# Performance work log

Measured on AMD Instinct MI355X. Metric: run time of the kernel, lower is better.

The kernel has to match this reference:

```python
"""Hybrid bidirectional encoder trunk: DEPTH sandwich-normalised residual layers.

Each layer:
  h  = RMSNorm_pre(x)
  z  = h @ W_in                      single combined projection, columns partitioned into
                                     [MLA c_q | MLA c_kv | MLA k_rope | dilated q | dilated k | dilated v |
                                      diff q | diff k | diff v | 3 branch gates]
  A  = multi-head latent attention (low-rank q and kv, decoupled shared rotary key), dense, bidirectional
  B  = dilated sliding-window attention, patterns (128,1),(512,4),(2048,16), keys gathered by stride,
       groups combined with weights proportional to their softmax denominators (+ T5 relative bias)
  C  = differential attention (two softmax maps, learned lambda, per-head RMSNorm) (+ T5 relative bias)
  m  = sum_b sigmoid(g_b(h)) * (branch_b @ W_branch_b)   per-channel gated merge
  x  = x + RMSNorm_post(m @ W_out)
  x  = x + RMSNorm_post2(relu(RMSNorm_pre2(x) @ W_up)^2 @ W_down)
Inputs: x (BATCH, SEQ, D_MODEL) float32, positions (BATCH, SEQ) int32, parameters stacked over DEPTH,
one T5 bias table (32, 20) shared by all layers. Output: (BATCH, SEQ, D_MODEL).
"""
import math
import jax, jax.numpy as jnp
from jax import lax
import numpy as np

D_MODEL = 1024
BATCH = 8
SEQ = 4096
DEPTH = 4

MLA_HEADS = 8
MLA_Q_RANK = 256
MLA_KV_RANK = 128
MLA_NOPE = 64
MLA_ROPE = 32
MLA_V = 64
ROPE_BASE = 10000.0
DIL_PATTERNS = ((128, 1), (512, 4), (2048, 16))
DIL_GROUPS = 3
DIL_HEADS = 4
DIL_QK = 64
DIL_V = 128
DIFF_HEADS = 4
DIFF_QK = 64
DIFF_V = 2 * DIFF_QK
REL_BUCKETS = 32
REL_MAX_DIST = 128
DIL_BIAS_COLS = DIL_GROUPS * DIL_HEADS
N_BIAS = DIL_BIAS_COLS + 2 * DIFF_HEADS
N_BRANCH = 3
BRANCH_W = 512
D_FF = 4 * D_MODEL
Q_BLOCK = 128
EPS = 1e-6
NEG = -1e30

COL_SIZES = (
    MLA_Q_RANK, MLA_KV_RANK, MLA_ROPE,
    DIL_GROUPS * DIL_HEADS * DIL_QK, DIL_GROUPS * DIL_HEADS * DIL_QK, DIL_HEADS * DIL_V,
    2 * DIFF_HEADS * DIFF_QK, 2 * DIFF_HEADS * DIFF_QK, DIFF_HEADS * DIFF_V,
    N_BRANCH * D_MODEL,
)
IN_COLS = sum(COL_SIZES)
COL_SPLITS = tuple(int(v) for v in np.cumsum(COL_SIZES)[:-1])


f32 = jnp.float32


def _rmsnorm(x, g):
    x32 = x.astype(f32)
    y = x32 * lax.rsqrt(jnp.mean(x32 * x32, axis=-1, keepdims=True) + EPS)
    return (y * g.astype(f32)).astype(x.dtype)


def _rope(x, pos):
    half = x.shape[-1] // 2
    inv = ROPE_BASE ** (-jnp.arange(half, dtype=f32) / half)
    ang = pos.astype(f32)[:, :, None] * inv
    cos = jnp.cos(ang)[:, :, None, :]
    sin = jnp.sin(ang)[:, :, None, :]
    x32 = x.astype(f32)
    x1, x2 = x32[..., :half], x32[..., half:]
    return jnp.concatenate([x1 * cos - x2 * sin, x2 * cos + x1 * sin], axis=-1).astype(x.dtype)


def _rel_bucket(rel):
    nb = REL_BUCKETS // 2
    max_exact = nb // 2
    ret = jnp.where(rel > 0, nb, 0)
    n = jnp.abs(rel)
    large = max_exact + (jnp.log(jnp.maximum(n, 1).astype(f32) / max_exact)
                         / math.log(REL_MAX_DIST / max_exact) * (nb - max_exact)).astype(jnp.int32)
    large = jnp.minimum(large, nb - 1)
    return ret + jnp.where(n < max_exact, n, large)


def _to_blocks(x):
    b, s = x.shape[:2]
    x = x.reshape((b, s // Q_BLOCK, Q_BLOCK) + x.shape[2:])
    return jnp.moveaxis(x, 1, 0)


def _from_blocks(y):
    y = jnp.moveaxis(y, 0, 1)
    return y.reshape((y.shape[0], y.shape[1] * y.shape[2]) + y.shape[3:])


def _mla(c_q, c_kv, k_r, pos, w_uq, g_q, w_ukv, g_kv):
    q = jnp.einsum('bsr,rhd->bshd', _rmsnorm(c_q, g_q), w_uq)
    kv = jnp.einsum('bsr,rhd->bshd', _rmsnorm(c_kv, g_kv), w_ukv)
    q = jnp.concatenate([q[..., :MLA_NOPE], _rope(q[..., MLA_NOPE:], pos)], axis=-1)
    k_rope = _rope(k_r[:, :, None, :], pos)
    k = jnp.concatenate([kv[..., :MLA_NOPE],
                         jnp.broadcast_to(k_rope, kv.shape[:3] + (MLA_ROPE,))], axis=-1)
    v = kv[..., MLA_NOPE:]
    scale = (MLA_NOPE + MLA_ROPE) ** -0.5

    def block(qb):
        s = jnp.einsum('bqhd,bkhd->bhqk', qb, k).astype(f32) * scale
        p = jax.nn.softmax(s, axis=-1).astype(v.dtype)
        return jnp.einsum('bhqk,bkhd->bqhd', p, v)

    o = _from_blocks(lax.map(block, _to_blocks(q)))
    return o.reshape(o.shape[:2] + (MLA_HEADS * MLA_V,))


def _dilated_group(q, k, v, tab_g, window, dil):
    b, n_seq, h, _ = q.shape
    half = window // (2 * dil)
    bs = half
    L = n_seq // dil
    nblk = -(-L // bs)
    Lp = nblk * bs

    def strided(x, lo, hi):
        x = jnp.swapaxes(x.reshape((b, L, dil) + x.shape[2:]), 1, 2)
        return jnp.pad(x, ((0, 0), (0, 0), (lo, hi), (0, 0), (0, 0)))

    def bands(x):
        xs = strided(x, bs, Lp - L + bs).reshape((b, dil, nblk + 2, bs) + x.shape[2:])
        return jnp.concatenate([xs[:, :, :-2], xs[:, :, 1:-1], xs[:, :, 2:]], axis=3)

    qs = strided(q, 0, Lp - L).reshape((b, dil, nblk, bs) + q.shape[2:])
    kb = bands(k)
    vb = bands(v)
    qi = jnp.arange(bs)[:, None]
    kj = jnp.arange(3 * bs)[None, :] - bs
    rel = kj - qi
    kidx = jnp.arange(nblk)[:, None, None] * bs + kj[None]
    mask = (jnp.abs(rel) <= half)[None] & (kidx >= 0) & (kidx < L)
    bias = jnp.transpose(tab_g.astype(f32)[_rel_bucket(rel * dil)], (2, 0, 1))
    s = jnp.einsum('brnqhd,brnkhd->brnhqk', qs, kb).astype(f32) * (DIL_QK ** -0.5) + bias
    s = jnp.where(mask[None, None, :, None], s, NEG)
    lse = jax.nn.logsumexp(s, axis=-1)
    p = jnp.exp(s - lse[..., None]).astype(v.dtype)
    o = jnp.einsum('brnhqk,brnkhd->brnqhd', p, vb)

    def unstrided(y):
        y = y.reshape((b, dil, Lp) + y.shape[4:])[:, :, :L]
        return jnp.swapaxes(y, 1, 2).reshape((b, n_seq) + y.shape[3:])

    return unstrided(o), unstrided(jnp.swapaxes(lse, 3, 4)[..., None])[..., 0]


def _dilated(q, k, v, bias_tab):
    outs, lses = [], []
    for g in range(DIL_GROUPS):
        window, dil = DIL_PATTERNS[g]
        o, l = _dilated_group(q[:, :, g], k[:, :, g], v,
                              bias_tab[:, g * DIL_HEADS:(g + 1) * DIL_HEADS], window, dil)
        outs.append(o)
        lses.append(l)
    alpha = jax.nn.softmax(jnp.stack(lses, axis=0), axis=0)
    o = jnp.einsum('gbsh,gbshd->bshd', alpha, jnp.stack(outs, axis=0).astype(f32)).astype(v.dtype)
    return o.reshape(o.shape[:2] + (DIL_HEADS * DIL_V,))


def _diff(q, k, v, pos, bias_tab, lq1, lk1, lq2, lk2, g_sub, layer):
    lam_init = 0.8 - 0.6 * math.exp(-0.3 * layer)
    lam = (jnp.exp(jnp.sum(lq1.astype(f32) * lk1.astype(f32)))
           - jnp.exp(jnp.sum(lq2.astype(f32) * lk2.astype(f32))) + lam_init)
    tab = bias_tab[:, DIL_BIAS_COLS:].astype(f32).reshape(REL_BUCKETS, 2, DIFF_HEADS)
    scale = DIFF_QK ** -0.5

    def block(args):
        qb, pb = args
        s = jnp.einsum('bqmhd,bkmhd->bmhqk', qb, k).astype(f32) * scale
        rel = pos[:, None, :] - pb[:, :, None]
        s = s + jnp.transpose(tab[_rel_bucket(rel)], (0, 3, 4, 1, 2))
        p = jax.nn.softmax(s, axis=-1)
        w = (p[:, 0] - lam * p[:, 1]).astype(v.dtype)
        return jnp.einsum('bhqk,bkhd->bqhd', w, v)

    o = _from_blocks(lax.map(block, (_to_blocks(q), _to_blocks(pos))))
    o = (_rmsnorm(o, g_sub).astype(f32) * (1.0 - lam_init)).astype(v.dtype)
    return o.reshape(o.shape[:2] + (DIFF_HEADS * DIFF_V,))


def setup_inputs(seed: int = 0) -> dict:
    key = jax.random.key(seed)
    ks = jax.random.split(key, 24)

    def nrm(k, shape, scale):
        return jax.random.normal(k, shape, dtype=f32) * scale

    def gain(k, shape):
        return 1.0 + 0.05 * jax.random.normal(k, shape, dtype=f32)

    positions = jnp.broadcast_to(jnp.arange(SEQ, dtype=jnp.int32)[None, :], (BATCH, SEQ))
    return {
        'x': nrm(ks[0], (BATCH, SEQ, D_MODEL), 1.0),
        'positions': positions,
        'rel_bias': nrm(ks[1], (REL_BUCKETS, N_BIAS), 0.3),
        'g_mix_pre': gain(ks[2], (DEPTH, D_MODEL)),
        'w_in': nrm(ks[3], (DEPTH, D_MODEL, IN_COLS), D_MODEL ** -0.5),
        'g_q': gain(ks[4], (DEPTH, MLA_Q_RANK)),
        'w_uq': nrm(ks[5], (DEPTH, MLA_Q_RANK, MLA_HEADS, MLA_NOPE + MLA_ROPE), MLA_Q_RANK ** -0.5),
        'g_kv': gain(ks[6], (DEPTH, MLA_KV_RANK)),
        'w_ukv': nrm(ks[7], (DEPTH, MLA_KV_RANK, MLA_HEADS, MLA_NOPE + MLA_V), MLA_KV_RANK ** -0.5),
        'lam_q1': nrm(ks[8], (DEPTH, DIFF_QK), 0.1),
        'lam_k1': nrm(ks[9], (DEPTH, DIFF_QK), 0.1),
        'lam_q2': nrm(ks[10], (DEPTH, DIFF_QK), 0.1),
        'lam_k2': nrm(ks[11], (DEPTH, DIFF_QK), 0.1),
        'g_diff_sub': gain(ks[12], (DEPTH, DIFF_V)),
        'w_branch': nrm(ks[13], (DEPTH, N_BRANCH, BRANCH_W, D_MODEL), BRANCH_W ** -0.5),
        'w_out': nrm(ks[14], (DEPTH, D_MODEL, D_MODEL), D_MODEL ** -0.5),
        'g_mix_post': gain(ks[15], (DEPTH, D_MODEL)),
        'g_mlp_pre': gain(ks[16], (DEPTH, D_MODEL)),
        'w_up': nrm(ks[17], (DEPTH, D_MODEL, D_FF), D_MODEL ** -0.5),
        'w_down': nrm(ks[18], (DEPTH, D_FF, D_MODEL), D_FF ** -0.5),
        'g_mlp_post': gain(ks[19], (DEPTH, D_MODEL)),
    }


def reference(x, positions, rel_bias, g_mix_pre, w_in, g_q, w_uq, g_kv, w_ukv,
              lam_q1, lam_k1, lam_q2, lam_k2, g_diff_sub, w_branch, w_out, g_mix_post,
              g_mlp_pre, w_up, w_down, g_mlp_post):
    b, s, _ = x.shape
    for l in range(DEPTH):
        h = _rmsnorm(x, g_mix_pre[l])
        z = h @ w_in[l]
        (c_q, c_kv, k_r, dq, dk, dv, fq, fk, fv, gz) = jnp.split(z, COL_SPLITS, axis=-1)
        o_a = _mla(c_q, c_kv, k_r, positions, w_uq[l], g_q[l], w_ukv[l], g_kv[l])
        o_b = _dilated(dq.reshape(b, s, DIL_GROUPS, DIL_HEADS, DIL_QK),
                       dk.reshape(b, s, DIL_GROUPS, DIL_HEADS, DIL_QK),
                       dv.reshape(b, s, DIL_HEADS, DIL_V), rel_bias)
        o_c = _diff(fq.reshape(b, s, 2, DIFF_HEADS, DIFF_QK),
                    fk.reshape(b, s, 2, DIFF_HEADS, DIFF_QK),
                    fv.reshape(b, s, DIFF_HEADS, DIFF_V), positions, rel_bias,
                    lam_q1[l], lam_k1[l], lam_q2[l], lam_k2[l], g_diff_sub[l], l)
        gates = jax.nn.sigmoid(gz.astype(f32)).astype(x.dtype).reshape(b, s, N_BRANCH, D_MODEL)
        merged = (gates[:, :, 0] * (o_a @ w_branch[l, 0])
                  + gates[:, :, 1] * (o_b @ w_branch[l, 1])
                  + gates[:, :, 2] * (o_c @ w_branch[l, 2]))
        x = x + _rmsnorm(merged @ w_out[l], g_mix_post[l])
        h2 = _rmsnorm(x, g_mlp_pre[l])
        f = jnp.square(jax.nn.relu(h2 @ w_up[l])) @ w_down[l]
        x = x + _rmsnorm(f, g_mlp_post[l])
    return x
```

## Files before the change

kernel.hip:

```cpp
#include <hip/hip_runtime.h>
#include <hip/hip_cooperative_groups.h>
#include <cstdio>
#include <cstdint>
#include <cmath>
namespace cg = cooperative_groups;

#define LAS __attribute__((address_space(3)))
typedef float f32x2 __attribute__((ext_vector_type(2)));
typedef float f32x16 __attribute__((ext_vector_type(16)));
typedef unsigned u32x2 __attribute__((ext_vector_type(2)));
typedef short s16x4 __attribute__((ext_vector_type(4)));
typedef __bf16 bf16x2_t __attribute__((ext_vector_type(2)));
__device__ __forceinline__ unsigned pk2(float lo, float hi) { f32x2 v = {lo, hi}; bf16x2_t b = __builtin_convertvector(v, bf16x2_t); return __builtin_bit_cast(unsigned, b); }
__device__ __forceinline__ float bflo(unsigned w) { return __uint_as_float(w << 16); }
__device__ __forceinline__ float bfhi(unsigned w) { return __uint_as_float(w & 0xffff0000u); }
__device__ __forceinline__ float wave_sum(float v) {
#pragma unroll
    for (int o = 1; o < 64; o <<= 1) v += __shfl_xor(v, o);
    return v;
}

constexpr int DM = 1024, SEQ = 4096, BATCH = 8, DEPTH = 4, MALL = BATCH * SEQ, CB = 4, MC = CB * SEQ, NCHUNK = 2;
constexpr int NZ = 7168, FF = 4096, INC = 7072;
constexpr float EPS = 1e-6f, LOG2E = 1.4426950408889634f;
constexpr size_t MiB = 1u << 20;
constexpr size_t WS_SSQ = 1 * MiB, WS_SSKV = 1 * MiB + 512 * 1024, WS_SSY = 2 * MiB, WS_LSE = 3 * MiB, WS_TMM = 3 * MiB + 800 * 1024;
constexpr size_t WS_ROPE = 4 * MiB;
constexpr size_t WS_WIN = 8 * MiB, WS_WUQ = 22 * MiB, WS_WUKV = 22 * MiB + 512 * 1024, WS_WBR = 23 * MiB, WS_WOUT = 26 * MiB, WS_WUP = 28 * MiB, WS_WDN = 36 * MiB;
constexpr size_t WS_XN = 44 * MiB;
constexpr size_t WS_G = 108 * MiB;
constexpr size_t WS_CQ = 204 * MiB, WS_CKV = 212 * MiB, WS_KR = 216 * MiB;
constexpr size_t WS_DQ = 218 * MiB, WS_DK = 242 * MiB, WS_DV = 266 * MiB, WS_FQ = 282 * MiB, WS_FK = 298 * MiB, WS_FV = 314 * MiB;
constexpr size_t WS_Q = 330 * MiB, WS_KV = 354 * MiB;
constexpr size_t WS_OA = 386 * MiB;
constexpr size_t WS_PB = 434 * MiB;
constexpr size_t WS_END = 482 * MiB;
constexpr size_t WS_U = 108 * MiB;
constexpr size_t WS_Y = 236 * MiB;
namespace pg8 {
#define PG8_LAS __attribute__((address_space(3)))
typedef unsigned short bf16_t;
typedef short bf16x8 __attribute__((ext_vector_type(8)));
typedef float f32x4 __attribute__((ext_vector_type(4)));
typedef unsigned u32x4 __attribute__((ext_vector_type(4)));
constexpr int BM = 256, BK = 64, HALF = 128, HTB = HALF * BK * 2  , STAGE_BYTES = 8 * HTB, NXCD = 8, WGM = 8;

__host__ __device__ __forceinline__ int lds_byte(int r, int c) { const int st = (r >> 4) * 2 + (c >> 5), rr = r & 15, cc = c & 31, ob = rr * 64 + cc * 2; return st * 1024 + (ob ^ (((ob >> 9) & 1) << 5)); }
__host__ __device__ __forceinline__ void stage_rc(int b, int& R, int& C) { const int st = b / 1024, sb = b % 1024, swz = sb ^ (((sb >> 9) & 1) << 5); R = (st >> 1) * 16 + swz / 64; C = (st & 1) * 32 + (swz % 64) / 2; }
__host__ __device__ __forceinline__ int perm32(int rho) { const int n = rho >> 4, i = rho & 15; return 8 * (i >> 2) + 4 * n + (i & 3); }

struct Unit { int pm, pn; };
struct Gemm { const bf16_t* A; const bf16_t* Bt; int M, N, K, lda, ldb; };

struct StaticOrder {
    int nM, nN, nwg, G, c;
    __host__ __device__ void init(int M, int N, int G_, int c_) { nM = M / BM; nN = N / BM; nwg = nM * nN; G = G_; c = c_; }
    __host__ __device__ bool next(int i, Unit& u) const {
        const long L = (long)i * G + c; if (L >= nwg) return false;
        int wgid = (int)L; { const int q = nwg / NXCD, r = nwg % NXCD, xcd = wgid % NXCD, off = wgid / NXCD; wgid = (xcd < r ? xcd * (q + 1) : r * (q + 1) + (xcd - r) * q) + off; }
        const int nig = WGM * nN, gid = wgid / nig, fm = gid * WGM, gsz = (nM - fm) < WGM ? (nM - fm) : WGM;
        u.pm = fm + ((wgid % nig) % gsz); u.pn = (wgid % nig) / gsz; return true;
    }
    __device__ __forceinline__ void a_ready(const Unit&) const {}
    __device__ __forceinline__ void done(const Unit&) const {}
};


template <class Epi, class Sched, bool ALIGN_EPI = false, bool SP2 = false>
__device__ __forceinline__ void gemm_phase(PG8_LAS unsigned char* lds, const Gemm g, const Sched& S, const Epi& E) {
    int tid = threadIdx.x; asm volatile("" : "+v"(tid));
    const int wid = __builtin_amdgcn_readfirstlane(tid >> 6), lane = tid & 63, wr = wid >> 2, wc = wid & 3, fr = lane & 15, fq = lane >> 4;
    int K = g.K; asm volatile("" : "+s"(K)); const int nt = K / BK;
    unsigned voffA[2], voffB[2];
#pragma unroll
    for (int i = 0; i < 2; ++i) { int R, C; stage_rc(tid * 16 + i * 8192, R, C); const int Rb = Epi::PERM ? ((R & ~31) + perm32(R & 31)) : R;
        voffA[i] = (unsigned)(R * g.lda + C) * 2u; voffB[i] = (unsigned)(Rb * g.ldb + C) * 2u; }
    const size_t kstep = (size_t)(BK * 2);
    const size_t hstepA = (size_t)HALF * g.lda * 2, hstepB = (size_t)HALF * g.ldb * 2;
    const size_t tstepA = 2 * hstepA, tstepB = 2 * hstepB;
    const unsigned ldsw = (unsigned)wid * 1024u;
    const int aoff = lds_byte(wr * 64 + fr, fq * 8), boff = lds_byte(wc * 32 + fr, fq * 8);
#define PG8_SA(b, h) (((b) * 2 + (h)) * HTB)
#define PG8_SB(b, h) ((4 + (b) * 2 + (h)) * HTB)
#define PG8_STAGE(bufoff, gbase, voff) do { _Pragma("unroll") for (int _i = 0; _i < 2; ++_i) \
        __builtin_amdgcn_global_load_lds((const unsigned*)((const char*)(gbase) + (voff)[_i]), (PG8_LAS unsigned*)(lds + (bufoff) + ldsw + _i * 8192), 16, 0, 0); } while (0)
#define PG8_LDA(dst, b, h) do { _Pragma("unroll") for (int m = 0; m < 4; ++m) _Pragma("unroll") for (int k = 0; k < 2; ++k) dst[m][k] = *(const PG8_LAS bf16x8*)(lds + PG8_SA(b, h) + aoff + m * 2048 + k * 1024); } while (0)
#define PG8_LDB(dst, b, h) do { _Pragma("unroll") for (int n = 0; n < 2; ++n) _Pragma("unroll") for (int k = 0; k < 2; ++k) dst[n][k] = *(const PG8_LAS bf16x8*)(lds + PG8_SB(b, h) + boff + n * 2048 + k * 1024); } while (0)
#define PG8_MMA(ai, bj, At, Bt) do { __builtin_amdgcn_s_setprio(1); _Pragma("unroll") for (int m = 0; m < 4; ++m) _Pragma("unroll") for (int n = 0; n < 2; ++n) _Pragma("unroll") for (int k = 0; k < 2; ++k) \
        acc[ai][bj][m][n] = __builtin_amdgcn_mfma_f32_16x16x32_bf16(Bt[n][k], At[m][k], acc[ai][bj][m][n], 0, 0, 0); __builtin_amdgcn_s_setprio(0); } while (0)
#define PG8_WAIT_V(n) asm volatile("s_waitcnt vmcnt(" #n ")" ::: "memory")
#define PG8_WAIT_L(n) asm volatile("s_waitcnt lgkmcnt(" #n ")" ::: "memory")
#define PG8_BAR __builtin_amdgcn_s_barrier()
#define PG8_SCHED __builtin_amdgcn_sched_barrier(0)
    Unit cur, nxt; int ui = 0;
    if (!S.next(0, cur)) return;
    f32x4 acc[2][2][4][2];
#pragma unroll
    for (int a = 0; a < 2; ++a)
#pragma unroll
        for (int b = 0; b < 2; ++b)
#pragma unroll
            for (int m = 0; m < 4; ++m)
#pragma unroll
                for (int n = 0; n < 2; ++n) acc[a][b][m][n] = (f32x4){0.f, 0.f, 0.f, 0.f};
    bf16x8 At[4][2], B0[2][2], B1[2][2];
    const char* cA = (const char*)g.A + (size_t)cur.pm * tstepA; const char* cB = (const char*)g.Bt + (size_t)cur.pn * tstepB;
    S.a_ready(cur);
    if constexpr (SP2) {
        PG8_STAGE(PG8_SB(0, 0), cB, voffB); PG8_STAGE(PG8_SB(0, 1), cB + hstepB, voffB); PG8_STAGE(PG8_SA(0, 0), cA, voffA); PG8_STAGE(PG8_SA(0, 1), cA + hstepA, voffA);
        if (wr == 1) PG8_BAR;
        PG8_WAIT_V(2); PG8_BAR;
        PG8_STAGE(PG8_SB(1, 0), cB + kstep, voffB); PG8_STAGE(PG8_SA(1, 0), cA + kstep, voffA); PG8_STAGE(PG8_SB(1, 1), cB + hstepB + kstep, voffB);
        PG8_WAIT_V(6); PG8_BAR;
    } else {
        PG8_STAGE(PG8_SB(0, 0), cB, voffB); PG8_STAGE(PG8_SA(0, 0), cA, voffA); PG8_STAGE(PG8_SB(0, 1), cB + hstepB, voffB); PG8_STAGE(PG8_SA(0, 1), cA + hstepA, voffA);
        if (wr == 1) PG8_BAR;
        PG8_WAIT_V(4); PG8_BAR;
        PG8_STAGE(PG8_SB(1, 0), cB + kstep, voffB); PG8_STAGE(PG8_SA(1, 0), cA + kstep, voffA); PG8_STAGE(PG8_SB(1, 1), cB + hstepB + kstep, voffB);
        PG8_WAIT_V(6); PG8_BAR;
    }
    for (;;) {
        const bool has_next = S.next(ui + 1, nxt);
        const char* nA = has_next ? (const char*)g.A + (size_t)nxt.pm * tstepA : cA; const char* nB = has_next ? (const char*)g.Bt + (size_t)nxt.pn * tstepB : cB;
        for (int t = 0; t < nt; t += 2) {
            const bool last = (t == nt - 2);
            const char* a1 = cA + (size_t)(t + 1) * kstep;
            const char* a2 = last ? nA : cA + (size_t)(t + 2) * kstep; const char* b2 = last ? nB : cB + (size_t)(t + 2) * kstep;
            const char* a3 = a2 + kstep; const char* b3 = b2 + kstep;
            if (last && has_next) S.a_ready(nxt);
            if constexpr (SP2) {
            PG8_LDB(B0, 0, 0); PG8_LDB(B1, 0, 1); PG8_SCHED; PG8_LDA(At, 0, 0); PG8_STAGE(PG8_SA(1, 1), a1 + hstepA, voffA);
            PG8_WAIT_V(8); PG8_WAIT_L(0); PG8_BAR; PG8_MMA(0, 0, At, B0); PG8_MMA(0, 1, At, B1); PG8_BAR; PG8_SCHED;
            PG8_LDA(At, 0, 1); PG8_STAGE(PG8_SB(0, 0), b2, voffB); PG8_STAGE(PG8_SB(0, 1), b2 + hstepB, voffB); PG8_STAGE(PG8_SA(0, 0), a2, voffA);
            PG8_WAIT_V(8); PG8_WAIT_L(0); PG8_BAR; PG8_MMA(1, 0, At, B0); PG8_MMA(1, 1, At, B1); PG8_BAR; PG8_SCHED;
            PG8_LDB(B0, 1, 0); PG8_LDB(B1, 1, 1); PG8_SCHED; PG8_LDA(At, 1, 0); PG8_STAGE(PG8_SA(0, 1), a2 + hstepA, voffA);
            PG8_WAIT_V(8); PG8_WAIT_L(0); PG8_BAR; PG8_MMA(0, 0, At, B0); PG8_MMA(0, 1, At, B1); PG8_BAR; PG8_SCHED;
            PG8_LDA(At, 1, 1); PG8_STAGE(PG8_SB(1, 0), b3, voffB); PG8_STAGE(PG8_SB(1, 1), b3 + hstepB, voffB); PG8_STAGE(PG8_SA(1, 0), a3, voffA);
            PG8_WAIT_V(8); PG8_WAIT_L(0); PG8_BAR; PG8_MMA(1, 0, At, B0); PG8_MMA(1, 1, At, B1); PG8_BAR; PG8_SCHED;
            } else {
            PG8_LDB(B0, 0, 0); PG8_SCHED; PG8_LDA(At, 0, 0); PG8_STAGE(PG8_SA(1, 1), a1 + hstepA, voffA);
            PG8_WAIT_L(8); PG8_BAR; PG8_WAIT_L(0); PG8_MMA(0, 0, At, B0); PG8_BAR; PG8_SCHED;
            PG8_LDB(B1, 0, 1); PG8_STAGE(PG8_SB(0, 0), b2, voffB);
            PG8_BAR; PG8_WAIT_L(0); PG8_MMA(0, 1, At, B1); PG8_BAR;
            PG8_LDA(At, 0, 1); PG8_STAGE(PG8_SA(0, 0), a2, voffA);
            PG8_BAR; PG8_WAIT_L(0); PG8_MMA(1, 0, At, B0); PG8_BAR; PG8_SCHED;
            PG8_STAGE(PG8_SB(0, 1), b2 + hstepB, voffB);
            PG8_WAIT_V(6); PG8_BAR; PG8_MMA(1, 1, At, B1); PG8_BAR;
            PG8_LDB(B0, 1, 0); PG8_SCHED; PG8_LDA(At, 1, 0); PG8_STAGE(PG8_SA(0, 1), a2 + hstepA, voffA);
            PG8_WAIT_L(8); PG8_BAR; PG8_WAIT_L(0); PG8_MMA(0, 0, At, B0); PG8_BAR; PG8_SCHED;
            PG8_LDB(B1, 1, 1); PG8_STAGE(PG8_SB(1, 0), b3, voffB);
            PG8_BAR; PG8_WAIT_L(0); PG8_MMA(0, 1, At, B1); PG8_BAR;
            PG8_LDA(At, 1, 1); PG8_STAGE(PG8_SA(1, 0), a3, voffA);
            PG8_BAR; PG8_WAIT_L(0); PG8_MMA(1, 0, At, B0); PG8_BAR; PG8_SCHED;
            PG8_STAGE(PG8_SB(1, 1), b3 + hstepB, voffB);
            PG8_WAIT_V(6); PG8_BAR; PG8_MMA(1, 1, At, B1); PG8_BAR;
            }
        }
        if constexpr (ALIGN_EPI) { if (wr == 0) PG8_BAR; }
        if constexpr (!Epi::AFTER_DRAIN) { E(acc, cur, wr, wc, fr, fq); S.done(cur); }
        if (!has_next) break;
#pragma unroll
        for (int a = 0; a < 2; ++a)
#pragma unroll
            for (int b = 0; b < 2; ++b)
#pragma unroll
                for (int m = 0; m < 4; ++m)
#pragma unroll
                    for (int n = 0; n < 2; ++n) acc[a][b][m][n] = (f32x4){0.f, 0.f, 0.f, 0.f};
        cur = nxt; cA = nA; cB = nB; ++ui;
        if constexpr (ALIGN_EPI) { if (wr == 1) PG8_BAR; }
    }
    PG8_WAIT_V(0);
    if constexpr (!ALIGN_EPI) { if (wr == 0) PG8_BAR; }
    PG8_BAR;
    if constexpr (Epi::AFTER_DRAIN) { E.fused(acc, cur, wr, wc, fr, fq, lds, wid, lane); S.done(cur); }
#undef PG8_SA
#undef PG8_SB
#undef PG8_STAGE
#undef PG8_LDA
#undef PG8_LDB
#undef PG8_MMA
#undef PG8_WAIT_V
#undef PG8_WAIT_L
#undef PG8_BAR
#undef PG8_SCHED
}
}

using pg8::bf16_t; using pg8::f32x4; using pg8::u32x4; using pg8::bf16x8;
constexpr float QSCALE_MLA = 0.10206207261596575f * LOG2E;
constexpr float QSCALE_64 = 0.125f * LOG2E;
__device__ __forceinline__ float sigmoidf_fast(float v) { return __builtin_amdgcn_rcpf(1.f + __builtin_amdgcn_exp2f(-v * LOG2E)); }
__device__ __forceinline__ u32x4 pack8(const f32x4 a, const f32x4 b) { u32x4 w; w.x = pk2(a[0], a[1]); w.y = pk2(a[2], a[3]); w.z = pk2(b[0], b[1]); w.w = pk2(b[2], b[3]); return w; }
__device__ __forceinline__ void rope8(f32x4& a, f32x4& b, const f32x4 c, const f32x4 s) {
    f32x4 ra, rb;
    ra[0] = a[0] * c[0] - a[1] * s[0]; ra[1] = a[1] * c[0] + a[0] * s[0];
    ra[2] = a[2] * c[1] - a[3] * s[1]; ra[3] = a[3] * c[1] + a[2] * s[1];
    rb[0] = b[0] * c[2] - b[1] * s[2]; rb[1] = b[1] * c[2] + b[0] * s[2];
    rb[2] = b[2] * c[3] - b[3] * s[3]; rb[3] = b[3] * c[3] + b[2] * s[3];
    a = ra; b = rb;
}

struct EpiZ {
    static constexpr bool PERM = true, AFTER_DRAIN = false;
    unsigned char* ws; const float* rope; int tok0;
    __device__ __forceinline__ void operator()(const f32x4 (&acc)[2][2][4][2], const pg8::Unit& u, int wr, int wc, int fr, int fq) const {
        const int pn = u.pn, row0 = u.pm * 256 + wr * 64 + fr, cl = wc * 32 + 8 * fq;
        if (pn == 12) {
            bf16_t* CQ = (bf16_t*)(ws + WS_CQ); float* SSQ = (float*)(ws + WS_SSQ);
#pragma unroll
            for (int ai = 0; ai < 2; ++ai)
#pragma unroll
                for (int m = 0; m < 4; ++m) { const int r = row0 + ai * 128 + m * 16; float s = 0.f;
#pragma unroll
                    for (int bj = 0; bj < 2; ++bj) { const f32x4 v0 = acc[ai][bj][m][0], v1 = acc[ai][bj][m][1];
                        s += (v0[0] * v0[0] + v0[1] * v0[1]) + (v0[2] * v0[2] + v0[3] * v0[3]) + (v1[0] * v1[0] + v1[1] * v1[1]) + (v1[2] * v1[2] + v1[3] * v1[3]);
                        *(u32x4*)(CQ + (size_t)r * 256 + bj * 128 + cl) = pack8(v0, v1); }
                    s += __shfl_xor(s, 16); s += __shfl_xor(s, 32);
                    if (fq == 0) SSQ[r * 4 + wc] = s; }
        } else if (pn == 13) {
            bf16_t* CKV = (bf16_t*)(ws + WS_CKV); bf16_t* KR = (bf16_t*)(ws + WS_KR); float* SSKV = (float*)(ws + WS_SSKV);
#pragma unroll
            for (int ai = 0; ai < 2; ++ai)
#pragma unroll
                for (int m = 0; m < 4; ++m) { const int r = row0 + ai * 128 + m * 16;
                    const f32x4 v0 = acc[ai][0][m][0], v1 = acc[ai][0][m][1];
                    float s = (v0[0] * v0[0] + v0[1] * v0[1]) + (v0[2] * v0[2] + v0[3] * v0[3]) + (v1[0] * v1[0] + v1[1] * v1[1]) + (v1[2] * v1[2] + v1[3] * v1[3]);
                    *(u32x4*)(CKV + (size_t)r * 128 + cl) = pack8(v0, v1);
                    s += __shfl_xor(s, 16); s += __shfl_xor(s, 32);
                    if (fq == 0) SSKV[r * 4 + wc] = s;
                    if (wc == 0) { f32x4 a = acc[ai][1][m][0], b = acc[ai][1][m][1];
                        const float* rp = rope + (size_t)(tok0 + r) * 32 + 4 * fq;
                        rope8(a, b, *(const f32x4*)rp, *(const f32x4*)(rp + 16));
                        *(u32x4*)(KR + (size_t)r * 32 + 8 * fq) = pack8(a, b); }
                    asm volatile("" ::: "memory"); }
        } else {
            bf16_t* base; int ldc, col; float sc = 1.f; const bool sig = pn < 12;
            if (pn < 12) { base = (bf16_t*)(ws + WS_G); ldc = 3072; col = pn * 256; }
            else if (pn < 17) { base = (bf16_t*)(ws + WS_DQ); ldc = 768; col = (pn - 14) * 256; sc = QSCALE_64; }
            else if (pn < 20) { base = (bf16_t*)(ws + WS_DK); ldc = 768; col = (pn - 17) * 256; }
            else if (pn < 22) { base = (bf16_t*)(ws + WS_DV); ldc = 512; col = (pn - 20) * 256; }
            else if (pn < 24) { base = (bf16_t*)(ws + WS_FQ); ldc = 512; col = (pn - 22) * 256; sc = QSCALE_64; }
            else if (pn < 26) { base = (bf16_t*)(ws + WS_FK); ldc = 512; col = (pn - 24) * 256; }
            else { base = (bf16_t*)(ws + WS_FV); ldc = 512; col = (pn - 26) * 256; }
#pragma unroll
            for (int ai = 0; ai < 2; ++ai)
#pragma unroll
                for (int m = 0; m < 4; ++m) { bf16_t* rowp = base + (size_t)(row0 + ai * 128 + m * 16) * ldc + col + cl;
#pragma unroll
                    for (int bj = 0; bj < 2; ++bj) { f32x4 v0 = acc[ai][bj][m][0] * sc, v1 = acc[ai][bj][m][1] * sc;
                        if (sig) {
#pragma unroll
                            for (int e = 0; e < 4; ++e) { v0[e] = sigmoidf_fast(v0[e]); v1[e] = sigmoidf_fast(v1[e]); } }
                        *(u32x4*)(rowp + bj * 128) = pack8(v0, v1); } }
        }
    }
};

struct EpiUpQ {
    static constexpr bool PERM = true, AFTER_DRAIN = false;
    unsigned char* ws; const float* rope; int tok0;
    __device__ __forceinline__ void operator()(const f32x4 (&acc)[2][2][4][2], const pg8::Unit& u, int wr, int wc, int fr, int fq) const {
        bf16_t* Q = (bf16_t*)(ws + WS_Q); const float* SSQ = (const float*)(ws + WS_SSQ);
        const int row0 = u.pm * 256 + wr * 64 + fr, cl = wc * 32 + 8 * fq;
#pragma unroll
        for (int ai = 0; ai < 2; ++ai)
#pragma unroll
            for (int m = 0; m < 4; ++m) { const int r = row0 + ai * 128 + m * 16;
                const f32x4 ss = *(const f32x4*)(SSQ + r * 4);
                const float rs = QSCALE_MLA * __builtin_amdgcn_rsqf(((ss[0] + ss[1]) + (ss[2] + ss[3])) * (1.f / 256.f) + EPS);
#pragma unroll
                for (int bj = 0; bj < 2; ++bj) { f32x4 a = acc[ai][bj][m][0] * rs, b = acc[ai][bj][m][1] * rs;
                    const int slab = u.pn * 8 + bj * 4 + wc;
                    if (slab % 3 == 2) { const float* rp = rope + (size_t)(tok0 + r) * 32 + 4 * fq; rope8(a, b, *(const f32x4*)rp, *(const f32x4*)(rp + 16)); }
                    *(u32x4*)(Q + (size_t)r * 768 + u.pn * 256 + bj * 128 + cl) = pack8(a, b); }
                asm volatile("" ::: "memory"); }
    }
};
struct EpiUpKV {
    static constexpr bool PERM = true, AFTER_DRAIN = false;
    unsigned char* ws;
    __device__ __forceinline__ void operator()(const f32x4 (&acc)[2][2][4][2], const pg8::Unit& u, int wr, int wc, int fr, int fq) const {
        bf16_t* KV = (bf16_t*)(ws + WS_KV); const float* SS = (const float*)(ws + WS_SSKV);
        const int row0 = u.pm * 256 + wr * 64 + fr, cl = wc * 32 + 8 * fq;
#pragma unroll
        for (int ai = 0; ai < 2; ++ai)
#pragma unroll
            for (int m = 0; m < 4; ++m) { const int r = row0 + ai * 128 + m * 16;
                const f32x4 ss = *(const f32x4*)(SS + r * 4);
                const float rs = __builtin_amdgcn_rsqf(((ss[0] + ss[1]) + (ss[2] + ss[3])) * (1.f / 128.f) + EPS);
#pragma unroll
                for (int bj = 0; bj < 2; ++bj) *(u32x4*)(KV + (size_t)r * 1024 + u.pn * 256 + bj * 128 + cl) = pack8(acc[ai][bj][m][0] * rs, acc[ai][bj][m][1] * rs);
                asm volatile("" ::: "memory"); }
    }
};
struct EpiMerge {
    static constexpr bool PERM = true, AFTER_DRAIN = false;
    unsigned char* ws; bf16_t* MG;
    __device__ __forceinline__ void operator()(const f32x4 (&acc)[2][2][4][2], const pg8::Unit& u, int wr, int wc, int fr, int fq) const {
        const bf16_t* G = (const bf16_t*)(ws + WS_G); float* T = (float*)(ws + WS_Y);
        const int b = u.pm >> 6, pml = u.pm & 63, pnl = u.pn & 3;
        const int row0 = pml * 256 + wr * 64 + fr, col0 = pnl * 256 + wc * 32 + 8 * fq;
#pragma unroll
        for (int ai = 0; ai < 2; ++ai)
#pragma unroll
            for (int m = 0; m < 4; ++m) { const int r = row0 + ai * 128 + m * 16;
#pragma unroll
                for (int bj = 0; bj < 2; ++bj) { const int c = col0 + bj * 128;
                    const u32x4 gw = *(const u32x4*)(G + (size_t)r * 3072 + b * 1024 + c);
                    f32x4 g0 = {bflo(gw.x), bfhi(gw.x), bflo(gw.y), bfhi(gw.y)}, g1 = {bflo(gw.z), bfhi(gw.z), bflo(gw.w), bfhi(gw.w)};
                    f32x4 v0 = acc[ai][bj][m][0] * g0, v1 = acc[ai][bj][m][1] * g1;
                    float* tp = T + (size_t)r * 1024 + c;
                    if (b > 0) { v0 += *(const f32x4*)tp; v1 += *(const f32x4*)(tp + 4); }
                    if (b < 2) { *(f32x4*)tp = v0; *(f32x4*)(tp + 4) = v1; }
                    else *(u32x4*)(MG + (size_t)r * 1024 + c) = pack8(v0, v1); }
                asm volatile("" ::: "memory"); }
    }
};
struct EpiF32 {
    static constexpr bool PERM = false, AFTER_DRAIN = false;
    unsigned char* ws;
    __device__ __forceinline__ void operator()(const f32x4 (&acc)[2][2][4][2], const pg8::Unit& u, int wr, int wc, int fr, int fq) const {
        float* Y = (float*)(ws + WS_Y); float* SS = (float*)(ws + WS_SSY);
        const int row0 = u.pm * 256 + wr * 64 + fr, col0 = u.pn * 256 + wc * 32 + 4 * fq;
#pragma unroll
        for (int ai = 0; ai < 2; ++ai)
#pragma unroll
            for (int m = 0; m < 4; ++m) { const int r = row0 + ai * 128 + m * 16; float s = 0.f;
#pragma unroll
                for (int bj = 0; bj < 2; ++bj)
#pragma unroll
                    for (int n = 0; n < 2; ++n) { const f32x4 v = acc[ai][bj][m][n]; s += (v[0] * v[0] + v[1] * v[1]) + (v[2] * v[2] + v[3] * v[3]);
                        *(f32x4*)(Y + (size_t)r * 1024 + col0 + bj * 128 + n * 16) = v; }
                s += __shfl_xor(s, 16); s += __shfl_xor(s, 32);
                if (fq == 0) SS[r * 16 + u.pn * 4 + wc] = s; }
    }
};
struct EpiUp {
    static constexpr bool PERM = true, AFTER_DRAIN = false;
    unsigned char* ws;
    __device__ __forceinline__ void operator()(const f32x4 (&acc)[2][2][4][2], const pg8::Unit& u, int wr, int wc, int fr, int fq) const {
        bf16_t* U = (bf16_t*)(ws + WS_U);
        const int row0 = u.pm * 256 + wr * 64 + fr, col0 = u.pn * 256 + wc * 32 + 8 * fq;
#pragma unroll
        for (int ai = 0; ai < 2; ++ai)
#pragma unroll
            for (int m = 0; m < 4; ++m) { bf16_t* rowp = U + (size_t)(row0 + ai * 128 + m * 16) * FF + col0;
#pragma unroll
                for (int bj = 0; bj < 2; ++bj) { f32x4 v0 = acc[ai][bj][m][0], v1 = acc[ai][bj][m][1];
#pragma unroll
                    for (int e = 0; e < 4; ++e) { const float a = fmaxf(v0[e], 0.f), b = fmaxf(v1[e], 0.f); v0[e] = a * a; v1[e] = b * b; }
                    *(u32x4*)(rowp + bj * 128) = pack8(v0, v1); } }
    }
};
struct MergeOrder {
    int G, c;
    __device__ bool next(int i, pg8::Unit& u) const { const int tile = c + G * (i / 3), b = i % 3; if (tile >= 256) return false; u.pm = b * 64 + (tile >> 2); u.pn = b * 4 + (tile & 3); return true; }
    __device__ __forceinline__ void a_ready(const pg8::Unit&) const {}
    __device__ __forceinline__ void done(const pg8::Unit&) const {}
};

struct AUnit {
    const bf16_t* q; long qs; const bf16_t* k; long ks; const bf16_t* k2; long k2s; const bf16_t* v; long vs;
    bf16_t* o; long os; float* lse; long lses;
    const int* posq; const int* posk; const int* tmm;
    int t0, t1, tq0, dil, bcol;
};
__device__ __forceinline__ int t5_bucket(int rel) {
    const int n = rel < 0 ? -rel : rel;
    const int b = n < 8 ? n : n < 12 ? 8 : n < 16 ? 9 : n < 23 ? 10 : n < 32 ? 11 : n < 46 ? 12 : n < 64 ? 13 : n < 91 ? 14 : 15;
    return b + (rel > 0 ? 16 : 0);
}
__device__ __forceinline__ int crow(int r, int hi) { return (r & 3) + 8 * (r >> 2) + 4 * hi; }
__device__ __forceinline__ int clamp128(int v) { return (v < -128 ? -128 : (v > 128 ? 128 : v)) + 128; }
typedef short v4i16_t __attribute__((ext_vector_type(4)));
__device__ __forceinline__ s16x4 vtr(const LAS unsigned char* p) { return __builtin_bit_cast(s16x4, __builtin_amdgcn_ds_read_tr16_b64_v4i16((LAS v4i16_t*)p)); }
__device__ __forceinline__ float max3f(float a, float b, float c) { float r; asm("v_max3_f32 %0, %1, %2, %3" : "=v"(r) : "v"(a), "v"(b), "v"(c)); return r; }
__device__ __forceinline__ float xhalf_max(float m) { auto rr = __builtin_amdgcn_permlane32_swap(__float_as_uint(m), __float_as_uint(m), false, false); return fmaxf(__uint_as_float(rr[0]), __uint_as_float(rr[1])); }
__device__ __forceinline__ float xhalf_sum(float m) { auto rr = __builtin_amdgcn_permlane32_swap(__float_as_uint(m), __float_as_uint(m), false, false); return __uint_as_float(rr[0]) + __uint_as_float(rr[1]); }

template <int MODE>
__device__ __forceinline__ void attn_unit(LAS unsigned char* lds, const AUnit& U, const float* __restrict__ rel_bias) {
    constexpr int DQK = MODE == 0 ? 96 : 64, DV = MODE == 0 ? 64 : 128;
    constexpr int KP = DQK * 2 + 16, VP = MODE == 0 ? 192 : 320;
    constexpr int KCPR = DQK / 8, VCPR = DV / 8, NKC = 64 * KCPR, NVC = 64 * VCPR, NS = DQK / 16, NB = DV / 32;
    constexpr int KBUF = 64 * 208, VBUF = 64 * 320, K_OFF = 0, V_OFF = 2 * KBUF, BT_OFF = V_OFF + 2 * VBUF;
    int tid = threadIdx.x; asm volatile("" : "+v"(tid));
    const int lane = tid & 63, wid = __builtin_amdgcn_readfirstlane(tid >> 6), q = lane & 31, hi = lane >> 5;
    LAS float* btab = (LAS float*)(lds + BT_OFF);
    if (MODE != 0) { for (int i = tid; i < 257; i += 512) btab[i] = LOG2E * rel_bias[t5_bucket(i - 128) * 20 + U.bcol]; }
    const bf16_t* src[3]; int dst[3];
    { const int row = tid >> 3, cc = tid & 7;
      src[0] = U.k + (long)row * U.ks + cc * 8 + (long)U.t0 * 64 * U.ks; dst[0] = K_OFF + row * KP + cc * 16;
      if (MODE == 0) {
          src[1] = U.v + (long)row * U.vs + cc * 8 + (long)U.t0 * 64 * U.vs; dst[1] = V_OFF + row * VP + cc * 16;
          const int r2 = (tid & 255) >> 2, c2 = tid & 3;
          src[2] = U.k2 + (long)r2 * U.k2s + c2 * 8 + (long)U.t0 * 64 * U.k2s; dst[2] = K_OFF + r2 * KP + 128 + c2 * 16;
      } else {
#pragma unroll
          for (int s = 1; s < 3; ++s) { const int c2 = tid + 512 * (s - 1), r2 = c2 >> 4, c3 = c2 & 15;
              src[s] = U.v + (long)r2 * U.vs + c3 * 8 + (long)U.t0 * 64 * U.vs; dst[s] = V_OFF + r2 * VP + c3 * 16; }
      } }
    const long step0 = 64 * U.ks, step1 = MODE == 0 ? 64 * U.vs : 64 * U.vs, step2 = MODE == 0 ? 64 * U.k2s : 64 * U.vs;
    const bool s2ok = MODE != 0 || tid < 256;
    const bf16_t* qrow = U.q + (long)(wid * 32 + q) * U.qs;
    bf16x8 qf[NS];
#pragma unroll
    for (int s = 0; s < NS; ++s) qf[s] = *(const bf16x8*)(qrow + 16 * s + 8 * hi);
    int pq = 0, qmin = 0, qmax = 0;
    if (MODE == 1) { pq = U.posq[wid * 32 + q]; qmin = pq; qmax = pq;
#pragma unroll
        for (int o = 1; o < 32; o <<= 1) { qmin = min(qmin, __shfl_xor(qmin, o)); qmax = max(qmax, __shfl_xor(qmax, o)); } }
    const int tq = U.tq0 + wid * 32 + q;
    const int wt0 = (U.tq0 >> 6) + (wid >> 1) - 1, wt1 = wt0 + 2;
    constexpr float THR = 8.f;
    float m_ref = 0.f, l_run = 0.f; bool first = true;
    f32x16 negm;
#pragma unroll
    for (int r = 0; r < 16; ++r) negm[r] = 0.f;
    f32x16 O[NB];
#pragma unroll
    for (int b = 0; b < NB; ++b)
#pragma unroll
        for (int r = 0; r < 16; ++r) O[b][r] = 0.f;
    u32x4 st[3];
    st[0] = *(const u32x4*)src[0]; st[1] = *(const u32x4*)src[1]; st[2] = *(const u32x4*)src[2]; src[0] += step0; src[1] += step1; src[2] += step2;
    *(LAS u32x4*)(lds + dst[0]) = st[0]; *(LAS u32x4*)(lds + dst[1]) = st[1]; if (s2ok) *(LAS u32x4*)(lds + dst[2]) = st[2];
    __syncthreads();
    for (int t = U.t0; t < U.t1; ++t) {
        const int buf = (t - U.t0) & 1;
        const bool more = t + 1 < U.t1;
        if (more) { st[0] = *(const u32x4*)src[0]; st[1] = *(const u32x4*)src[1]; st[2] = *(const u32x4*)src[2]; src[0] += step0; src[1] += step1; src[2] += step2; }
        if (MODE != 2 || (t >= wt0 && t <= wt1)) {
            const LAS unsigned char* kb = lds + K_OFF + buf * KBUF + q * KP + hi * 16;
            f32x16 p0, p1;
            { bf16x8 ka[NS], kc[NS];
#pragma unroll
              for (int s = 0; s < NS; ++s) { ka[s] = *(const LAS bf16x8*)(kb + s * 32); kc[s] = *(const LAS bf16x8*)(kb + 32 * KP + s * 32); }
              p0 = __builtin_amdgcn_mfma_f32_32x32x16_bf16(ka[0], qf[0], negm, 0, 0, 0);
              p1 = __builtin_amdgcn_mfma_f32_32x32x16_bf16(kc[0], qf[0], negm, 0, 0, 0);
#pragma unroll
              for (int s = 1; s < NS; ++s) {
                p0 = __builtin_amdgcn_mfma_f32_32x32x16_bf16(ka[s], qf[s], p0, 0, 0, 0);
                p1 = __builtin_amdgcn_mfma_f32_32x32x16_bf16(kc[s], qf[s], p1, 0, 0, 0); } }
            if (MODE == 0) asm volatile("s_nop 15\n\ts_nop 7" : "+v"(p0), "+v"(p1));
            const LAS unsigned char* vb = lds + V_OFF + buf * VBUF + (4 * hi + ((lane & 15) >> 2)) * VP + ((lane >> 4) & 1) * 32 + (lane & 3) * 8;
            s16x4 vlo[NB], vhi[NB];
#pragma unroll
            for (int b = 0; b < NB; ++b) { vlo[b] = vtr(vb + b * 64); vhi[b] = vtr(vb + 8 * VP + b * 64); }
            if (MODE == 1) {
                const int kmin = __builtin_amdgcn_readfirstlane(U.tmm[2 * t]), kmax = __builtin_amdgcn_readfirstlane(U.tmm[2 * t + 1]);
                if (kmin - qmax >= 128) { const float c = btab[256];
#pragma unroll
                    for (int r = 0; r < 16; ++r) { p0[r] += c; p1[r] += c; } }
                else if (kmax - qmin <= -128) { const float c = btab[0];
#pragma unroll
                    for (int r = 0; r < 16; ++r) { p0[r] += c; p1[r] += c; } }
                else { const int pk = U.posk[64 * t + lane];
#pragma unroll
                    for (int r = 0; r < 16; ++r) { const int kv = crow(r, hi); const int a = __shfl(pk, kv), b = __shfl(pk, kv + 32);
                        p0[r] += btab[clamp128(a - pq)]; p1[r] += btab[clamp128(b - pq)]; } }
            }
            if (MODE == 2) {
#pragma unroll
                for (int r = 0; r < 16; ++r) { const int rel0 = 64 * t + crow(r, hi) - tq, rel1 = rel0 + 32;
                    const float b0 = btab[clamp128(rel0 * U.dil)], b1 = btab[clamp128(rel1 * U.dil)];
                    p0[r] = (rel0 >= -64 && rel0 <= 64) ? p0[r] + b0 : -INFINITY;
                    p1[r] = (rel1 >= -64 && rel1 <= 64) ? p1[r] + b1 : -INFINITY; }
            }
            float mx;
            { float a = max3f(p0[0], p0[1], p1[0]), b = max3f(p0[2], p0[3], p1[1]); a = max3f(a, p1[2], p1[3]);
#pragma unroll
              for (int r = 4; r < 16; r += 4) { a = max3f(a, p0[r], p0[r + 1]); b = max3f(b, p0[r + 2], p0[r + 3]); a = max3f(a, p1[r], p1[r + 1]); b = max3f(b, p1[r + 2], p1[r + 3]); }
              mx = xhalf_max(fmaxf(a, b)); }
            if (first || __any(mx > THR)) {
                float dl = first ? (mx > -1e30f ? mx : 0.f) : fmaxf(mx, 0.f);
                first = false;
                m_ref += dl;
#pragma unroll
                for (int r = 0; r < 16; ++r) { p0[r] -= dl; p1[r] -= dl; negm[r] = -m_ref; }
                const float f = __builtin_amdgcn_exp2f(-dl);
                l_run *= f;
#pragma unroll
                for (int b = 0; b < NB; ++b)
#pragma unroll
                    for (int r = 0; r < 16; ++r) O[b][r] *= f;
            }
            float ls0 = 0.f, ls1 = 0.f;
#pragma unroll
            for (int r = 0; r < 16; ++r) { p0[r] = __builtin_amdgcn_exp2f(p0[r]); p1[r] = __builtin_amdgcn_exp2f(p1[r]); }
#pragma unroll
            for (int r = 0; r < 16; r += 4) { ls0 += p0[r]; ls1 += p1[r]; ls0 += p0[r + 1]; ls1 += p1[r + 1]; ls0 += p0[r + 2]; ls1 += p1[r + 2]; ls0 += p0[r + 3]; ls1 += p1[r + 3]; asm volatile("" : "+v"(ls0), "+v"(ls1)); }
            l_run += ls0 + ls1;
            bf16x8 pw[4];
            { u32x4 w;
              w.x = pk2(p0[0], p0[1]); w.y = pk2(p0[2], p0[3]); w.z = pk2(p0[4], p0[5]); w.w = pk2(p0[6], p0[7]); pw[0] = __builtin_bit_cast(bf16x8, w);
              w.x = pk2(p0[8], p0[9]); w.y = pk2(p0[10], p0[11]); w.z = pk2(p0[12], p0[13]); w.w = pk2(p0[14], p0[15]); pw[1] = __builtin_bit_cast(bf16x8, w);
              w.x = pk2(p1[0], p1[1]); w.y = pk2(p1[2], p1[3]); w.z = pk2(p1[4], p1[5]); w.w = pk2(p1[6], p1[7]); pw[2] = __builtin_bit_cast(bf16x8, w);
              w.x = pk2(p1[8], p1[9]); w.y = pk2(p1[10], p1[11]); w.z = pk2(p1[12], p1[13]); w.w = pk2(p1[14], p1[15]); pw[3] = __builtin_bit_cast(bf16x8, w); }
#pragma unroll
            for (int ks = 0; ks < 4; ++ks) {
                s16x4 nlo[NB], nhi[NB];
                if (ks < 3) {
#pragma unroll
                    for (int b = 0; b < NB; ++b) { nlo[b] = vtr(vb + (ks + 1) * 16 * VP + b * 64); nhi[b] = vtr(vb + ((ks + 1) * 16 + 8) * VP + b * 64); } }
#pragma unroll
                for (int b = 0; b < NB; ++b) { const bf16x8 vf = {vlo[b][0], vlo[b][1], vlo[b][2], vlo[b][3], vhi[b][0], vhi[b][1], vhi[b][2], vhi[b][3]};
                    O[b] = __builtin_amdgcn_mfma_f32_32x32x16_bf16(vf, pw[ks], O[b], 0, 0, 0); }
                if (ks < 3) {
#pragma unroll
                    for (int b = 0; b < NB; ++b) { vlo[b] = nlo[b]; vhi[b] = nhi[b]; } }
            }
        }
        if (more) { const int kb1 = (buf ^ 1) * KBUF, vb1 = (buf ^ 1) * VBUF;
            *(LAS u32x4*)(lds + dst[0] + kb1) = st[0]; *(LAS u32x4*)(lds + dst[1] + vb1) = st[1];
            if (s2ok) *(LAS u32x4*)(lds + dst[2] + (MODE == 0 ? kb1 : vb1)) = st[2]; }
        __syncthreads();
    }
    const float m_run = m_ref;
    const float l_tot = xhalf_sum(l_run), inv = 1.f / l_tot;
    bf16_t* orow = U.o + (long)(wid * 32 + q) * U.os;
#pragma unroll
    for (int b = 0; b < NB; ++b)
#pragma unroll
        for (int g4 = 0; g4 < 4; ++g4) { u32x2 w; w.x = pk2(O[b][4 * g4] * inv, O[b][4 * g4 + 1] * inv); w.y = pk2(O[b][4 * g4 + 2] * inv, O[b][4 * g4 + 3] * inv);
            *(u32x2*)(orow + 32 * b + 8 * g4 + 4 * hi) = w; }
    if (MODE == 2) { if (hi == 0) U.lse[(long)(wid * 32 + q) * U.lses] = m_run + log2f(l_tot); }
}

struct Params { const float* in[21]; float* out; unsigned char* ws; double inv[16]; float lam_init[4]; int ph_lo, ph_hi; };
enum { I_X = 0, I_POS, I_RELB, I_GMIXPRE, I_WIN, I_GQ, I_WUQ, I_GKV, I_WUKV, I_LQ1, I_LK1, I_LQ2, I_LK2, I_GDIFF, I_WBR, I_WOUT, I_GMIXPOST, I_GMLPPRE, I_WUP, I_WDN, I_GMLPPOST };
constexpr int LDS_BYTES = 147456;

__device__ __forceinline__ void transpose_item(const float* __restrict__ W, int ldw, int srccol0, bool inter, const float* __restrict__ kscale, bf16_t* WT, int K, int drow0, int k0, LAS float* scr, int lane) {
    const int c = lane & 31, sc = inter ? ((c & 1) * 16 + (c >> 1)) : c;
#pragma unroll 8
    for (int i = 0; i < 32; ++i) { const int kk = 2 * i + (lane >> 5); float v = 0.f;
        if (srccol0 >= 0) { v = W[(size_t)(k0 + kk) * ldw + srccol0 + sc]; if (kscale) v *= kscale[k0 + kk]; }
        scr[kk * 33 + c] = v; }
    asm volatile("s_waitcnt lgkmcnt(0)" ::: "memory");
    const int ch = lane & 7;
#pragma unroll
    for (int j = 0; j < 4; ++j) { const int n = (lane >> 3) + 8 * j; const LAS float* s = scr + (8 * ch) * 33 + n;
        u32x4 o; o.x = pk2(s[0 * 33], s[1 * 33]); o.y = pk2(s[2 * 33], s[3 * 33]); o.z = pk2(s[4 * 33], s[5 * 33]); o.w = pk2(s[6 * 33], s[7 * 33]);
        *(u32x4*)(WT + (size_t)(drow0 + n) * K + k0 + 8 * ch) = o; }
    asm volatile("s_waitcnt lgkmcnt(0)" ::: "memory");
}
__device__ __forceinline__ void convert_layer(const Params& p, int l, LAS unsigned char* lds, int gw, int NGW, int wave, int lane) {
    LAS float* scr = (LAS float*)(lds + wave * 16384);
    unsigned char* ws = p.ws;
    constexpr int I_IN = 16 * 224, I_UQ = 4 * 24, I_UKV = 2 * 32, I_BR = 3 * 8 * 32, I_OUT = 16 * 32, I_UP = 16 * 128, I_DN = 64 * 32;
    constexpr int NIT = I_IN + I_UQ + I_UKV + I_BR + I_OUT + I_UP + I_DN;
    for (int it = gw; it < NIT; it += NGW) {
        int r = it;
        if (r < I_IN) { const int kb = r / 224, nb = r % 224, n = nb * 32; int sc; bool inter = false;
            if (n < 3072) sc = 4000 + n; else if (n < 3328) sc = n - 3072; else if (n < 3456) sc = 256 + (n - 3328); else if (n < 3488) { sc = 384; inter = true; } else if (n < 3584) sc = -1; else sc = n - 3168;
            transpose_item(p.in[I_WIN] + (size_t)l * DM * INC, INC, sc, inter, nullptr, (bf16_t*)(ws + WS_WIN), DM, n, kb * 64, scr, lane); continue; }
        r -= I_IN;
        if (r < I_UQ) { const int kb = r / 24, nb = r % 24;
            transpose_item(p.in[I_WUQ] + (size_t)l * 256 * 768, 768, nb * 32, (nb % 3) == 2, p.in[I_GQ] + l * 256, (bf16_t*)(ws + WS_WUQ), 256, nb * 32, kb * 64, scr, lane); continue; }
        r -= I_UQ;
        if (r < I_UKV) { const int kb = r / 32, nb = r % 32;
            transpose_item(p.in[I_WUKV] + (size_t)l * 128 * 1024, 1024, nb * 32, false, p.in[I_GKV] + l * 128, (bf16_t*)(ws + WS_WUKV), 128, nb * 32, kb * 64, scr, lane); continue; }
        r -= I_UKV;
        if (r < I_BR) { const int b = r / 256, r2 = r % 256, kb = r2 / 32, nb = r2 % 32;
            transpose_item(p.in[I_WBR] + ((size_t)l * 3 + b) * 512 * 1024, 1024, nb * 32, false, nullptr, (bf16_t*)(ws + WS_WBR), 512, b * 1024 + nb * 32, kb * 64, scr, lane); continue; }
        r -= I_BR;
        if (r < I_OUT) { const int kb = r / 32, nb = r % 32;
            transpose_item(p.in[I_WOUT] + (size_t)l * DM * DM, DM, nb * 32, false, nullptr, (bf16_t*)(ws + WS_WOUT), DM, nb * 32, kb * 64, scr, lane); continue; }
        r -= I_OUT;
        if (r < I_UP) { const int kb = r / 128, nb = r % 128;
            transpose_item(p.in[I_WUP] + (size_t)l * DM * FF, FF, nb * 32, false, nullptr, (bf16_t*)(ws + WS_WUP), DM, nb * 32, kb * 64, scr, lane); continue; }
        r -= I_UP;
        { const int kb = r / 32, nb = r % 32;
            transpose_item(p.in[I_WDN] + (size_t)l * FF * DM, DM, nb * 32, false, nullptr, (bf16_t*)(ws + WS_WDN), FF, nb * 32, kb * 64, scr, lane); }
    }
}
__device__ __forceinline__ void norm_row(const float* xsrc, float* xdst, const float* y, const float* ssy, const float* gpost, const float* gpre, bf16_t* xn, int lane) {
    f32x4 v[4];
#pragma unroll
    for (int j = 0; j < 4; ++j) v[j] = *(const f32x4*)(xsrc + 4 * lane + 256 * j);
    if (y) {
        float s = 0.f;
#pragma unroll
        for (int k = 0; k < 16; ++k) s += ssy[k];
        const float rs = 1.f / sqrtf(s * (1.f / 1024.f) + EPS);
#pragma unroll
        for (int j = 0; j < 4; ++j) { const f32x4 yy = *(const f32x4*)(y + 4 * lane + 256 * j), g = *(const f32x4*)(gpost + 4 * lane + 256 * j);
            v[j] += yy * rs * g; *(f32x4*)(xdst + 4 * lane + 256 * j) = v[j]; }
    }
    if (xn) {
        float s2 = 0.f;
#pragma unroll
        for (int j = 0; j < 4; ++j) s2 += (v[j][0] * v[j][0] + v[j][1] * v[j][1]) + (v[j][2] * v[j][2] + v[j][3] * v[j][3]);
        const float rs = 1.f / sqrtf(wave_sum(s2) * (1.f / 1024.f) + EPS);
#pragma unroll
        for (int j = 0; j < 4; ++j) { const f32x4 g = *(const f32x4*)(gpre + 4 * lane + 256 * j); const f32x4 o = v[j] * rs * g;
            u32x2 w; w.x = pk2(o[0], o[1]); w.y = pk2(o[2], o[3]); *(u32x2*)(xn + 4 * lane + 256 * j) = w; }
    }
}


typedef unsigned v4u __attribute__((ext_vector_type(4)));
#define XB_TMO      128
#define XB_XCNT(j)  (256  + 64 * (j))
#define XB_XSUB(j)  (1280 + 64 * (j))
#define XB_XGEN(j)  (2304 + 64 * (j))
#define XB_TOP      3328
#define XB_TOPGEN   3392
#define XCD_BAR_WORDS 3456
#define XB_SPIN_CAP (1u << 18)

__device__ __forceinline__ unsigned xb_ld(unsigned* p)              { return __hip_atomic_load(p, __ATOMIC_RELAXED, __HIP_MEMORY_SCOPE_AGENT); }
__device__ __forceinline__ unsigned xb_add(unsigned* p, unsigned v) { return __hip_atomic_fetch_add(p, v, __ATOMIC_RELAXED, __HIP_MEMORY_SCOPE_AGENT); }
__device__ __forceinline__ unsigned xb_xcc_id() { return (unsigned)__builtin_amdgcn_s_getreg((3 << 11) | 20) & 0xFu; }
#define XB_SPIN(cond, bar) do { unsigned _sp = 0; while (cond) { __builtin_amdgcn_s_sleep(1); \
    if ((++_sp & 255u) == 0u) { if (xb_ld(&(bar)[XB_TMO])) break; if (_sp > XB_SPIN_CAP) { atomicAdd(&(bar)[XB_TMO], 1u); break; } } } } while (0)

struct XcdBarrier {
    unsigned* bar; unsigned x;
    volatile LAS unsigned* st;
};

__device__ __forceinline__ XcdBarrier xcd_barrier_post(unsigned* bar, volatile LAS unsigned* st) {
    XcdBarrier b; b.bar = bar; b.x = xb_xcc_id(); b.st = st;
    if (threadIdx.x == 0) (void)xb_add(&bar[XB_XCNT(b.x)], 1u);
    return b;
}
__device__ __forceinline__ void xcd_barrier_complete(unsigned* bar, unsigned x, unsigned& nloc, unsigned& nx) {
    const unsigned G = gridDim.x * gridDim.y * gridDim.z;
    unsigned sum, cnt, mine, sp = 0u;
    for (;;) {
        sum = 0u; cnt = 0u; mine = 0u;
#pragma unroll
        for (unsigned j = 0; j < 16; ++j) { const unsigned c = xb_ld(&bar[XB_XCNT(j)]); sum += c; cnt += (c > 0u) ? 1u : 0u; mine = (j == x) ? c : mine; }
        if (sum == G) break;
        __builtin_amdgcn_s_sleep(1);
        if ((++sp & 255u) == 0u) { if (xb_ld(&bar[XB_TMO])) break; if (sp > XB_SPIN_CAP) { atomicAdd(&bar[XB_TMO], 1u); break; } }
    }
    nloc = mine > 0u ? mine : 1u; nx = cnt > 0u ? cnt : 1u;
}

__device__ __forceinline__ void xcd_barrier(const XcdBarrier& b) {
    asm volatile("s_waitcnt vmcnt(0)" ::: "memory");
    __syncthreads();
    if (threadIdx.x == 0) {
        unsigned* bar = b.bar;
        __builtin_amdgcn_s_waitcnt(0);
        unsigned nloc = b.st[0], nx = b.st[1];
        if (nloc == 0u) { xcd_barrier_complete(bar, b.x, nloc, nx); b.st[0] = nloc; b.st[1] = nx; }
        const unsigned old = xb_add(&bar[XB_XSUB(b.x)], 1u);
        const unsigned gen = old / nloc;
        if (old + 1u == (gen + 1u) * nloc) {
            __builtin_amdgcn_fence(__ATOMIC_RELEASE, "agent");
            asm volatile("s_waitcnt vmcnt(0)" ::: "memory");
            const unsigned og = xb_add(&bar[XB_TOP], 1u);
            const unsigned tg = og / nx;
            if (og + 1u == (tg + 1u) * nx) xb_add(&bar[XB_TOPGEN], 1u);
            else XB_SPIN(xb_ld(&bar[XB_TOPGEN]) == tg, bar);
            __builtin_amdgcn_fence(__ATOMIC_ACQUIRE, "agent");
            xb_add(&bar[XB_XGEN(b.x)], 1u);
            asm volatile("s_waitcnt vmcnt(0)" ::: "memory");
        } else {
            XB_SPIN(xb_ld(&bar[XB_XGEN(b.x)]) == gen, bar);
            __builtin_amdgcn_fence(__ATOMIC_ACQUIRE, "agent");
            asm volatile("s_waitcnt vmcnt(0)" ::: "memory");
        }
    }
    __syncthreads();
}

__global__ void __launch_bounds__(512, 2) fwd_megakernel(Params p) {
    extern __shared__ __attribute__((aligned(16))) unsigned char lds_raw[];
    LAS unsigned char* lds = (LAS unsigned char*)lds_raw;
    cg::grid_group grid = cg::this_grid();
    volatile LAS unsigned* xst = (volatile LAS unsigned*)(lds + 131072 + 64);
    if (threadIdx.x < 2) xst[threadIdx.x] = 0u;
    __syncthreads();
    XcdBarrier xbar; xbar.bar = (unsigned*)p.ws; xbar.x = 0; xbar.st = xst;
    for (int ph = p.ph_lo; ph < p.ph_hi; ++ph) {
    int tid = threadIdx.x; asm volatile("" : "+v"(tid) :: "memory");
    const int lane = tid & 63, wave = __builtin_amdgcn_readfirstlane(tid >> 6);
    const int G = gridDim.x, gw = blockIdx.x * 8 + wave, NGW = G * 8;
    unsigned char* ws = p.ws;
    const int* pos = (const int*)p.in[I_POS];

    if (ph == 0) {
        if (blockIdx.x == 0) for (int i = tid; i < 4096; i += 512) __hip_atomic_store((unsigned*)p.ws + i, 0u, __ATOMIC_RELAXED, __HIP_MEMORY_SCOPE_AGENT);
        convert_layer(p, 0, lds, gw, NGW, wave, lane);
        float* rope = (float*)(ws + WS_ROPE);
        for (int i = blockIdx.x * 512 + tid; i < MALL * 16; i += G * 512) { const int tok = i >> 4, f = i & 15;
            const double rev = (double)pos[tok] * p.inv[f] * 0.15915494309189535; const float fr = (float)(rev - floor(rev));
            rope[tok * 32 + f] = __builtin_amdgcn_cosf(fr); rope[tok * 32 + 16 + f] = __builtin_amdgcn_sinf(fr); }
        int* tmm = (int*)(ws + WS_TMM);
        for (int i = gw; i < BATCH * 64; i += NGW) { int v = pos[i * 64 + lane], mn = v, mx = v;
#pragma unroll
            for (int o = 1; o < 64; o <<= 1) { mn = min(mn, __shfl_xor(mn, o)); mx = max(mx, __shfl_xor(mx, o)); }
            if (lane == 0) { tmm[2 * i] = mn; tmm[2 * i + 1] = mx; } }
        for (int r = gw; r < MALL; r += NGW)
            norm_row(p.in[I_X] + (size_t)r * DM, nullptr, nullptr, nullptr, nullptr, p.in[I_GMIXPRE], (bf16_t*)(ws + WS_XN) + (size_t)r * DM, lane);
    } else {
            const int pq_ = ph - 1, l = pq_ / 20, c = (pq_ / 10) & 1, kind = pq_ % 10;
            bf16_t* XN = (bf16_t*)(ws + WS_XN) + (size_t)c * MC * DM;
            const int tok0 = c * MC;
            const float* rope = (const float*)(ws + WS_ROPE);
            if (kind == 0) {
                pg8::Gemm g{XN, (const bf16_t*)(ws + WS_WIN), MC, NZ, DM, DM, DM}; pg8::StaticOrder S; S.init(MC, NZ, G, (int)blockIdx.x);
                EpiZ E{ws, rope, tok0};
                pg8::gemm_phase<EpiZ, pg8::StaticOrder, true, true>(lds, g, S, E);
            }
            else if (kind == 1) {
                { pg8::Gemm g{(const bf16_t*)(ws + WS_CQ), (const bf16_t*)(ws + WS_WUQ), MC, 768, 256, 256, 256}; pg8::StaticOrder S; S.init(MC, 768, G, (int)blockIdx.x);
                  EpiUpQ E{ws, rope, tok0}; pg8::gemm_phase<EpiUpQ, pg8::StaticOrder, true, true>(lds, g, S, E); }
                { pg8::Gemm g{(const bf16_t*)(ws + WS_CKV), (const bf16_t*)(ws + WS_WUKV), MC, 1024, 128, 128, 128}; pg8::StaticOrder S; S.init(MC, 1024, G, (int)blockIdx.x);
                  EpiUpKV E{ws}; pg8::gemm_phase<EpiUpKV, pg8::StaticOrder, true, true>(lds, g, S, E); }
            }
            else if (kind == 2) {
                const float* relb = p.in[I_RELB];
                for (int u = blockIdx.x; u < 1792; u += G) {
                    AUnit U{};
                    if (u < 512) {
                        const int qb = u & 15, h = (u >> 4) & 3, m = (u >> 6) & 1, b = u >> 7; const long row0 = (long)b * SEQ;
                        U.q = (const bf16_t*)(ws + WS_FQ) + (row0 + 256 * qb) * 512 + (m * 4 + h) * 64; U.qs = 512;
                        U.k = (const bf16_t*)(ws + WS_FK) + row0 * 512 + (m * 4 + h) * 64; U.ks = 512; U.k2 = U.k; U.k2s = 0;
                        U.v = (const bf16_t*)(ws + WS_FV) + row0 * 512 + h * 128; U.vs = 512;
                        U.o = XN + ((long)m * MC + row0 + 256 * qb) * 512 + h * 128; U.os = 512;
                        U.posq = pos + tok0 + row0 + 256 * qb; U.posk = pos + tok0 + row0; U.tmm = (const int*)(ws + WS_TMM) + (c * CB + b) * 128;
                        U.t0 = 0; U.t1 = 64; U.bcol = 12 + m * 4 + h;
                        attn_unit<1>(lds, U, relb);
                    } else if (u < 1024) {
                        const int v = u - 512, qb = v & 15, h = (v >> 4) & 7, b = v >> 7; const long row0 = (long)b * SEQ;
                        U.q = (const bf16_t*)(ws + WS_Q) + (row0 + 256 * qb) * 768 + h * 96; U.qs = 768;
                        U.k = (const bf16_t*)(ws + WS_KV) + row0 * 1024 + h * 128; U.ks = 1024;
                        U.k2 = (const bf16_t*)(ws + WS_KR) + row0 * 32; U.k2s = 32;
                        U.v = (const bf16_t*)(ws + WS_KV) + row0 * 1024 + h * 128 + 64; U.vs = 1024;
                        U.o = (bf16_t*)(ws + WS_OA) + (row0 + 256 * qb) * 512 + h * 64; U.os = 512;
                        U.t0 = 0; U.t1 = 64;
                        attn_unit<0>(lds, U, relb);
                    } else {
                        const int v = u - 1024, u16 = v & 15, g = (v >> 4) % 3, bh = (v >> 4) / 3, h = bh & 3, b = bh >> 2;
                        const int dil = g == 0 ? 1 : (g == 1 ? 4 : 16), L = SEQ / dil, nblk = L / 256, rr = u16 / nblk, nb = u16 % nblk;
                        const long base = (long)b * SEQ + rr, qrow0 = base + (long)256 * nb * dil;
                        U.q = (const bf16_t*)(ws + WS_DQ) + qrow0 * 768 + (g * 4 + h) * 64; U.qs = 768L * dil;
                        U.k = (const bf16_t*)(ws + WS_DK) + base * 768 + (g * 4 + h) * 64; U.ks = 768L * dil; U.k2 = U.k; U.k2s = 0;
                        U.v = (const bf16_t*)(ws + WS_DV) + base * 512 + h * 128; U.vs = 512L * dil;
                        U.o = (bf16_t*)(ws + WS_PB) + ((long)g * MC + qrow0) * 512 + h * 128; U.os = 512L * dil;
                        U.lse = (float*)(ws + WS_LSE) + ((long)g * MC + qrow0) * 4 + h; U.lses = 4L * dil;
                        U.t0 = max(0, 4 * nb - 1); U.t1 = min(L / 64, 4 * nb + 5); U.tq0 = 256 * nb; U.dil = dil; U.bcol = g * 4 + h;
                        attn_unit<2>(lds, U, relb);
                    }
                }
            }
            else if (kind == 3) {
                const float a1 = wave_sum(p.in[I_LQ1][l * 64 + lane] * p.in[I_LK1][l * 64 + lane]), a2 = wave_sum(p.in[I_LQ2][l * 64 + lane] * p.in[I_LK2][l * 64 + lane]);
                const float lam_init = p.lam_init[l], lam = expf(a1) - expf(a2) + lam_init, osc = 1.f - lam_init;
                const bf16_t* PB = (const bf16_t*)(ws + WS_PB); const float* LSE = (const float*)(ws + WS_LSE);
                bf16_t* OB = (bf16_t*)(ws + WS_OA) + (size_t)MC * 512; bf16_t* OC = OB + (size_t)MC * 512;
                const float* gs = p.in[I_GDIFF] + l * 128 + (lane & 15) * 8;
                const f32x4 gs0 = *(const f32x4*)gs, gs1 = *(const f32x4*)(gs + 4);
                for (int r = gw; r < MC; r += NGW) {
                    const int h = lane >> 4;
                    const float l0 = LSE[(size_t)r * 4 + h], l1 = LSE[((size_t)MC + r) * 4 + h], l2 = LSE[((size_t)2 * MC + r) * 4 + h];
                    const float mx = fmaxf(l0, fmaxf(l1, l2));
                    float w0 = __builtin_amdgcn_exp2f(l0 - mx), w1 = __builtin_amdgcn_exp2f(l1 - mx), w2 = __builtin_amdgcn_exp2f(l2 - mx);
                    const float wi = 1.f / (w0 + w1 + w2); w0 *= wi; w1 *= wi; w2 *= wi;
                    const u32x4 x0 = *(const u32x4*)(PB + (size_t)r * 512 + lane * 8), x1 = *(const u32x4*)(PB + ((size_t)MC + r) * 512 + lane * 8), x2 = *(const u32x4*)(PB + ((size_t)2 * MC + r) * 512 + lane * 8);
                    u32x4 ob;
#pragma unroll
                    for (int e = 0; e < 4; ++e) ob[e] = pk2(w0 * bflo(x0[e]) + w1 * bflo(x1[e]) + w2 * bflo(x2[e]), w0 * bfhi(x0[e]) + w1 * bfhi(x1[e]) + w2 * bfhi(x2[e]));
                    *(u32x4*)(OB + (size_t)r * 512 + lane * 8) = ob;
                    const u32x4 c0 = *(const u32x4*)(XN + (size_t)r * 512 + lane * 8), c1 = *(const u32x4*)(XN + ((size_t)MC + r) * 512 + lane * 8);
                    float d[8]; float ss = 0.f;
#pragma unroll
                    for (int e = 0; e < 4; ++e) { d[2 * e] = bflo(c0[e]) - lam * bflo(c1[e]); d[2 * e + 1] = bfhi(c0[e]) - lam * bfhi(c1[e]); ss += d[2 * e] * d[2 * e] + d[2 * e + 1] * d[2 * e + 1]; }
                    ss += __shfl_xor(ss, 1); ss += __shfl_xor(ss, 2); ss += __shfl_xor(ss, 4); ss += __shfl_xor(ss, 8);
                    const float rs = osc / sqrtf(ss * (1.f / 128.f) + EPS);
                    u32x4 oc; oc.x = pk2(d[0] * rs * gs0[0], d[1] * rs * gs0[1]); oc.y = pk2(d[2] * rs * gs0[2], d[3] * rs * gs0[3]); oc.z = pk2(d[4] * rs * gs1[0], d[5] * rs * gs1[1]); oc.w = pk2(d[6] * rs * gs1[2], d[7] * rs * gs1[3]);
                    *(u32x4*)(OC + (size_t)r * 512 + lane * 8) = oc;
                }
            }
            else if (kind == 4) {
                pg8::Gemm g{(const bf16_t*)(ws + WS_OA), (const bf16_t*)(ws + WS_WBR), 3 * MC, 3 * DM, 512, 512, 512}; MergeOrder S{G, (int)blockIdx.x};
                EpiMerge E{ws, XN}; pg8::gemm_phase<EpiMerge, MergeOrder, true, true>(lds, g, S, E);
            }
            else if (kind == 5) {
                pg8::Gemm g{XN, (const bf16_t*)(ws + WS_WOUT), MC, DM, DM, DM, DM}; pg8::StaticOrder S; S.init(MC, DM, G, (int)blockIdx.x);
                EpiF32 E{ws}; pg8::gemm_phase<EpiF32, pg8::StaticOrder, true, true>(lds, g, S, E);
            }
            else if (kind == 6) {
                const float* xsrc = (l == 0 ? p.in[I_X] : p.out) + (size_t)tok0 * DM; float* xdst = p.out + (size_t)tok0 * DM;
                for (int r = gw; r < MC; r += NGW)
                    norm_row(xsrc + (size_t)r * DM, xdst + (size_t)r * DM, (const float*)(ws + WS_Y) + (size_t)r * DM, (const float*)(ws + WS_SSY) + r * 16, p.in[I_GMIXPOST] + l * DM, p.in[I_GMLPPRE] + l * DM, XN + (size_t)r * DM, lane);
            }
            else if (kind == 7) {
                pg8::Gemm g{XN, (const bf16_t*)(ws + WS_WUP), MC, FF, DM, DM, DM}; pg8::StaticOrder S; S.init(MC, FF, G, (int)blockIdx.x);
                EpiUp E{ws}; pg8::gemm_phase<EpiUp, pg8::StaticOrder, true, true>(lds, g, S, E);
            }
            else if (kind == 8) {
                pg8::Gemm g{(const bf16_t*)(ws + WS_U), (const bf16_t*)(ws + WS_WDN), MC, DM, FF, FF, FF}; pg8::StaticOrder S; S.init(MC, DM, G, (int)blockIdx.x);
                EpiF32 E{ws}; pg8::gemm_phase<EpiF32, pg8::StaticOrder, true, true>(lds, g, S, E);
            }
            else if (kind == 9) {
                float* xdst = p.out + (size_t)tok0 * DM; const bool lastl = l == DEPTH - 1;
                for (int r = gw; r < MC; r += NGW)
                    norm_row(xdst + (size_t)r * DM, xdst + (size_t)r * DM, (const float*)(ws + WS_Y) + (size_t)r * DM, (const float*)(ws + WS_SSY) + r * 16, p.in[I_GMLPPOST] + l * DM,
                             lastl ? nullptr : p.in[I_GMIXPRE] + (l + 1) * DM, lastl ? nullptr : XN + (size_t)r * DM, lane);
                if (c == NCHUNK - 1 && !lastl) { __syncthreads(); convert_layer(p, l + 1, lds, gw, NGW, wave, lane); }
            }
    }
    if (ph + 1 < p.ph_hi) {
        if (ph == 0) { grid.sync(); xbar = xcd_barrier_post((unsigned*)p.ws, xst); }
        else xcd_barrier(xbar);
    }
    }
}

constexpr int N_PHASES = 1 + DEPTH * NCHUNK * 10;
extern "C" void kernel_launch(void* const* d_in, const int* in_sizes, int n_in, void* d_out, int out_size, void* d_ws, size_t ws_size, hipStream_t stream) {
    static int grid = 0;
    if (grid == 0) {
        if (n_in != 21 || out_size != MALL * DM || ws_size < WS_END) { fprintf(stderr, "kernel_launch: unexpected shapes (n_in %d out %d ws %zu)\n", n_in, out_size, ws_size); grid = -1; return; }
        int dev = 0, cus = 0, per_cu = 0;
        (void)hipGetDevice(&dev); (void)hipDeviceGetAttribute(&cus, hipDeviceAttributeMultiprocessorCount, dev);
        (void)hipFuncSetAttribute((const void*)fwd_megakernel, hipFuncAttributeMaxDynamicSharedMemorySize, LDS_BYTES);
        (void)hipOccupancyMaxActiveBlocksPerMultiprocessor(&per_cu, (const void*)fwd_megakernel, 512, LDS_BYTES);
        if (per_cu < 1) per_cu = 1;
        grid = cus * per_cu;
    }
    if (grid < 0) return;
    Params p{};
    for (int i = 0; i < 21; ++i) p.in[i] = (const float*)d_in[i];
    p.out = (float*)d_out; p.ws = (unsigned char*)d_ws;
    for (int i = 0; i < 16; ++i) p.inv[i] = pow(10000.0, -(double)i / 16.0);
    for (int l = 0; l < 4; ++l) p.lam_init[l] = (float)(0.8 - 0.6 * exp(-0.3 * (double)l));
    p.ph_lo = 0; p.ph_hi = N_PHASES;
    void* args[] = {&p};
    hipError_t e = hipLaunchCooperativeKernel((const void*)fwd_megakernel, dim3(grid), dim3(512), args, LDS_BYTES, stream);
    if (e != hipSuccess) fprintf(stderr, "cooperative launch failed: %s (grid %d)\n", hipGetErrorString(e), grid);
}
```

Before: 11.05 ms.

## Fuse branch merge into single K-concatenated GEMM with mid-K gate rescaling

The three gated branch projections, previously three separate GEMM groups accumulating through an fp32 scratch buffer, become one GEMM with K=1536. Branch outputs are interleaved into a 1536-wide row and the branch weights are concatenated along K. The gates are applied by rescaling the accumulator at K boundaries (multiply by gate ratio) and by the last gate in the epilogue, which removes the fp32 read-modify-write traffic. Separately, the attention loop is refactored into a tile function with a two-register-set prefetch, and the dilated-attention positions are staged in LDS; the gate-ratio trick also risks precision issues when gates are tiny.

```diff
diff --git a/kernel.hip b/kernel.hip
--- a/kernel.hip
+++ b/kernel.hip
@@ -128,6 +128,7 @@
             const char* a2 = last ? nA : cA + (size_t)(t + 2) * kstep; const char* b2 = last ? nB : cB + (size_t)(t + 2) * kstep;
             const char* a3 = a2 + kstep; const char* b3 = b2 + kstep;
             if (last && has_next) S.a_ready(nxt);
+            if constexpr (Epi::HAS_MIDK) { if (t == 8 || t == 16) E.midk(acc, cur, t, wr, wc, fr, fq); }
             if constexpr (SP2) {
             PG8_LDB(B0, 0, 0); PG8_LDB(B1, 0, 1); PG8_SCHED; PG8_LDA(At, 0, 0); PG8_STAGE(PG8_SA(1, 1), a1 + hstepA, voffA);
             PG8_WAIT_V(8); PG8_WAIT_L(0); PG8_BAR; PG8_MMA(0, 0, At, B0); PG8_MMA(0, 1, At, B1); PG8_BAR; PG8_SCHED;
@@ -202,9 +203,10 @@
 }
 
 struct EpiZ {
-    static constexpr bool PERM = true, AFTER_DRAIN = false;
+    static constexpr bool PERM = true, AFTER_DRAIN = false, HAS_MIDK = false;
     unsigned char* ws; const float* rope; int tok0;
     __device__ __forceinline__ void operator()(const f32x4 (&acc)[2][2][4][2], const pg8::Unit& u, int wr, int wc, int fr, int fq) const {
+        unsigned char* ws = this->ws; asm volatile("" : "+s"(ws));
         const int pn = u.pn, row0 = u.pm * 256 + wr * 64 + fr, cl = wc * 32 + 8 * fq;
         if (pn == 12) {
             bf16_t* CQ = (bf16_t*)(ws + WS_CQ); float* SSQ = (float*)(ws + WS_SSQ);
@@ -258,9 +260,10 @@
 };
 
 struct EpiUpQ {
-    static constexpr bool PERM = true, AFTER_DRAIN = false;
+    static constexpr bool PERM = true, AFTER_DRAIN = false, HAS_MIDK = false;
     unsigned char* ws; const float* rope; int tok0;
     __device__ __forceinline__ void operator()(const f32x4 (&acc)[2][2][4][2], const pg8::Unit& u, int wr, int wc, int fr, int fq) const {
+        unsigned char* ws = this->ws; asm volatile("" : "+s"(ws));
         bf16_t* Q = (bf16_t*)(ws + WS_Q); const float* SSQ = (const float*)(ws + WS_SSQ);
         const int row0 = u.pm * 256 + wr * 64 + fr, cl = wc * 32 + 8 * fq;
 #pragma unroll
@@ -278,9 +281,10 @@
     }
 };
 struct EpiUpKV {
-    static constexpr bool PERM = true, AFTER_DRAIN = false;
+    static constexpr bool PERM = true, AFTER_DRAIN = false, HAS_MIDK = false;
     unsigned char* ws;
     __device__ __forceinline__ void operator()(const f32x4 (&acc)[2][2][4][2], const pg8::Unit& u, int wr, int wc, int fr, int fq) const {
+        unsigned char* ws = this->ws; asm volatile("" : "+s"(ws));
         bf16_t* KV = (bf16_t*)(ws + WS_KV); const float* SS = (const float*)(ws + WS_SSKV);
         const int row0 = u.pm * 256 + wr * 64 + fr, cl = wc * 32 + 8 * fq;
 #pragma unroll
@@ -295,32 +299,47 @@
     }
 };
 struct EpiMerge {
-    static constexpr bool PERM = true, AFTER_DRAIN = false;
+    static constexpr bool PERM = true, AFTER_DRAIN = false, HAS_MIDK = true;
     unsigned char* ws; bf16_t* MG;
+    static __device__ __forceinline__ void gate8(const bf16_t* p, f32x4& g0, f32x4& g1) { const u32x4 gw = *(const u32x4*)p;
+        g0 = (f32x4){bflo(gw.x), bfhi(gw.x), bflo(gw.y), bfhi(gw.y)}; g1 = (f32x4){bflo(gw.z), bfhi(gw.z), bflo(gw.w), bfhi(gw.w)}; }
+    __device__ __forceinline__ void midk(f32x4 (&acc)[2][2][4][2], const pg8::Unit& u, int t, int wr, int wc, int fr, int fq) const {
+        unsigned char* ws = this->ws; asm volatile("" : "+s"(ws));
+        const bf16_t* G = (const bf16_t*)(ws + WS_G) + (t == 8 ? 0 : 1024);
+        int zl = 0; asm volatile("" : "+v"(zl));
+        const int row0 = u.pm * 256 + wr * 64 + fr + zl, col0 = u.pn * 256 + wc * 32 + 8 * fq;
+#pragma unroll
+        for (int ai = 0; ai < 2; ++ai)
+#pragma unroll
+            for (int m = 0; m < 4; ++m) { const int r = row0 + ai * 128 + m * 16;
+#pragma unroll
+                for (int bj = 0; bj < 2; ++bj) { const bf16_t* gp = G + (size_t)r * 3072 + col0 + bj * 128;
+                    f32x4 a0, a1, b0, b1; gate8(gp, a0, a1); gate8(gp + 1024, b0, b1);
+#pragma unroll
+                    for (int e = 0; e < 4; ++e) { acc[ai][bj][m][0][e] *= a0[e] * __builtin_amdgcn_rcpf(fmaxf(b0[e], 1e-20f)); acc[ai][bj][m][1][e] *= a1[e] * __builtin_amdgcn_rcpf(fmaxf(b1[e], 1e-20f)); }
+                    asm volatile("" ::: "memory"); } }
+    }
     __device__ __forceinline__ void operator()(const f32x4 (&acc)[2][2][4][2], const pg8::Unit& u, int wr, int wc, int fr, int fq) const {
-        const bf16_t* G = (const bf16_t*)(ws + WS_G); float* T = (float*)(ws + WS_Y);
-        const int b = u.pm >> 6, pml = u.pm & 63, pnl = u.pn & 3;
-        const int row0 = pml * 256 + wr * 64 + fr, col0 = pnl * 256 + wc * 32 + 8 * fq;
+        unsigned char* ws = this->ws; asm volatile("" : "+s"(ws));
+        const bf16_t* G = (const bf16_t*)(ws + WS_G) + 2048;
+        const int row0 = u.pm * 256 + wr * 64 + fr, col0 = u.pn * 256 + wc * 32 + 8 * fq;
 #pragma unroll
         for (int ai = 0; ai < 2; ++ai)
 #pragma unroll
             for (int m = 0; m < 4; ++m) { const int r = row0 + ai * 128 + m * 16;
 #pragma unroll
-                for (int bj = 0; bj < 2; ++bj) { const int c = col0 + bj * 128;
-                    const u32x4 gw = *(const u32x4*)(G + (size_t)r * 3072 + b * 1024 + c);
-                    f32x4 g0 = {bflo(gw.x), bfhi(gw.x), bflo(gw.y), bfhi(gw.y)}, g1 = {bflo(gw.z), bfhi(gw.z), bflo(gw.w), bfhi(gw.w)};
-                    f32x4 v0 = acc[ai][bj][m][0] * g0, v1 = acc[ai][bj][m][1] * g1;
-                    float* tp = T + (size_t)r * 1024 + c;
-                    if (b > 0) { v0 += *(const f32x4*)tp; v1 += *(const f32x4*)(tp + 4); }
-                    if (b < 2) { *(f32x4*)tp = v0; *(f32x4*)(tp + 4) = v1; }
-                    else *(u32x4*)(MG + (size_t)r * 1024 + c) = pack8(v0, v1); }
+                for (int bj = 0; bj < 2; ++bj) { const int c = col0 + bj * 128; f32x4 g0, g1; gate8(G + (size_t)r * 3072 + c, g0, g1);
+#pragma unroll
+                    for (int e = 0; e < 4; ++e) { g0[e] = fmaxf(g0[e], 1e-20f); g1[e] = fmaxf(g1[e], 1e-20f); }
+                    *(u32x4*)(MG + (size_t)r * 1024 + c) = pack8(acc[ai][bj][m][0] * g0, acc[ai][bj][m][1] * g1); }
                 asm volatile("" ::: "memory"); }
     }
 };
 struct EpiF32 {
-    static constexpr bool PERM = false, AFTER_DRAIN = false;
+    static constexpr bool PERM = false, AFTER_DRAIN = false, HAS_MIDK = false;
     unsigned char* ws;
     __device__ __forceinline__ void operator()(const f32x4 (&acc)[2][2][4][2], const pg8::Unit& u, int wr, int wc, int fr, int fq) const {
+        unsigned char* ws = this->ws; asm volatile("" : "+s"(ws));
         float* Y = (float*)(ws + WS_Y); float* SS = (float*)(ws + WS_SSY);
         const int row0 = u.pm * 256 + wr * 64 + fr, col0 = u.pn * 256 + wc * 32 + 4 * fq;
 #pragma unroll
@@ -337,9 +356,10 @@
     }
 };
 struct EpiUp {
-    static constexpr bool PERM = true, AFTER_DRAIN = false;
+    static constexpr bool PERM = true, AFTER_DRAIN = false, HAS_MIDK = false;
     unsigned char* ws;
     __device__ __forceinline__ void operator()(const f32x4 (&acc)[2][2][4][2], const pg8::Unit& u, int wr, int wc, int fr, int fq) const {
+        unsigned char* ws = this->ws; asm volatile("" : "+s"(ws));
         bf16_t* U = (bf16_t*)(ws + WS_U);
         const int row0 = u.pm * 256 + wr * 64 + fr, col0 = u.pn * 256 + wc * 32 + 8 * fq;
 #pragma unroll
@@ -352,12 +372,6 @@
                     for (int e = 0; e < 4; ++e) { const float a = fmaxf(v0[e], 0.f), b = fmaxf(v1[e], 0.f); v0[e] = a * a; v1[e] = b * b; }
                     *(u32x4*)(rowp + bj * 128) = pack8(v0, v1); } }
     }
-};
-struct MergeOrder {
-    int G, c;
-    __device__ bool next(int i, pg8::Unit& u) const { const int tile = c + G * (i / 3), b = i % 3; if (tile >= 256) return false; u.pm = b * 64 + (tile >> 2); u.pn = b * 4 + (tile & 3); return true; }
-    __device__ __forceinline__ void a_ready(const pg8::Unit&) const {}
-    __device__ __forceinline__ void done(const pg8::Unit&) const {}
 };
 
 struct AUnit {
@@ -379,6 +393,95 @@
 __device__ __forceinline__ float xhalf_max(float m) { auto rr = __builtin_amdgcn_permlane32_swap(__float_as_uint(m), __float_as_uint(m), false, false); return fmaxf(__uint_as_float(rr[0]), __uint_as_float(rr[1])); }
 __device__ __forceinline__ float xhalf_sum(float m) { auto rr = __builtin_amdgcn_permlane32_swap(__float_as_uint(m), __float_as_uint(m), false, false); return __uint_as_float(rr[0]) + __uint_as_float(rr[1]); }
 
+
+template <int MODE, int NS, int NB, int KP, int VP>
+__device__ __forceinline__ void attn_tile(const LAS unsigned char* kbase, const LAS unsigned char* vbase, int t, const bf16x8 (&qf)[NS], f32x16& negm, float& m_ref, float& l_run, bool& first, f32x16 (&O)[NB],
+                                          int pq, int qmin, int qmax, int tq, int wt0, int wt1, int dil, const LAS float* btab, const LAS int* posl, const LAS int* tml, int lane, int q, int hi) {
+    constexpr float THR = 8.f; constexpr bool USE_NEGM = MODE == 0;
+        if (MODE != 2 || (t >= wt0 && t <= wt1)) {
+            const LAS unsigned char* kb = kbase + q * KP + hi * 16;
+            f32x16 p0, p1;
+            { bf16x8 ka[NS], kc[NS];
+#pragma unroll
+              for (int s = 0; s < NS; ++s) { ka[s] = *(const LAS bf16x8*)(kb + s * 32); kc[s] = *(const LAS bf16x8*)(kb + 32 * KP + s * 32); }
+              if (USE_NEGM) { p0 = __builtin_amdgcn_mfma_f32_32x32x16_bf16(ka[0], qf[0], negm, 0, 0, 0); p1 = __builtin_amdgcn_mfma_f32_32x32x16_bf16(kc[0], qf[0], negm, 0, 0, 0); }
+              else { const f32x16 z = {0.f, 0.f, 0.f, 0.f, 0.f, 0.f, 0.f, 0.f, 0.f, 0.f, 0.f, 0.f, 0.f, 0.f, 0.f, 0.f};
+                     p0 = __builtin_amdgcn_mfma_f32_32x32x16_bf16(ka[0], qf[0], z, 0, 0, 0); p1 = __builtin_amdgcn_mfma_f32_32x32x16_bf16(kc[0], qf[0], z, 0, 0, 0); }
+#pragma unroll
+              for (int s = 1; s < NS; ++s) {
+                p0 = __builtin_amdgcn_mfma_f32_32x32x16_bf16(ka[s], qf[s], p0, 0, 0, 0);
+                p1 = __builtin_amdgcn_mfma_f32_32x32x16_bf16(kc[s], qf[s], p1, 0, 0, 0); } }
+            if (MODE == 0) asm volatile("s_nop 15\n\ts_nop 7" : "+v"(p0), "+v"(p1));
+            const LAS unsigned char* vb = vbase + (4 * hi + ((lane & 15) >> 2)) * VP + ((lane >> 4) & 1) * 32 + (lane & 3) * 8;
+            s16x4 vlo[NB], vhi[NB];
+#pragma unroll
+            for (int b = 0; b < NB; ++b) { vlo[b] = vtr(vb + b * 64); vhi[b] = vtr(vb + 8 * VP + b * 64); }
+            if (MODE == 1) {
+                const int kmin = __builtin_amdgcn_readfirstlane(tml[2 * t]), kmax = __builtin_amdgcn_readfirstlane(tml[2 * t + 1]);
+                if (kmin - qmax >= 128) { const float c = btab[256] - m_ref;
+#pragma unroll
+                    for (int r = 0; r < 16; ++r) { p0[r] += c; p1[r] += c; } }
+                else if (kmax - qmin <= -128) { const float c = btab[0] - m_ref;
+#pragma unroll
+                    for (int r = 0; r < 16; ++r) { p0[r] += c; p1[r] += c; } }
+                else {
+#pragma unroll
+                    for (int r = 0; r < 16; ++r) { const int kv = 64 * t + crow(r, hi); const int a = posl[kv], b = posl[kv + 32];
+                        p0[r] += btab[clamp128(a - pq)] - m_ref; p1[r] += btab[clamp128(b - pq)] - m_ref; } }
+            }
+            if (MODE == 2) {
+#pragma unroll
+                for (int r = 0; r < 16; ++r) { const int rel0 = 64 * t + crow(r, hi) - tq, rel1 = rel0 + 32;
+                    const float b0 = btab[clamp128(rel0 * dil)] - m_ref, b1 = btab[clamp128(rel1 * dil)] - m_ref;
+                    p0[r] = (rel0 >= -64 && rel0 <= 64) ? p0[r] + b0 : -INFINITY;
+                    p1[r] = (rel1 >= -64 && rel1 <= 64) ? p1[r] + b1 : -INFINITY; }
+            }
+            float mx;
+            { float a = max3f(p0[0], p0[1], p1[0]), b = max3f(p0[2], p0[3], p1[1]); a = max3f(a, p1[2], p1[3]);
+#pragma unroll
+              for (int r = 4; r < 16; r += 4) { a = max3f(a, p0[r], p0[r + 1]); b = max3f(b, p0[r + 2], p0[r + 3]); a = max3f(a, p1[r], p1[r + 1]); b = max3f(b, p1[r + 2], p1[r + 3]); }
+              mx = xhalf_max(fmaxf(a, b)); }
+            if (first || __any(mx > THR)) {
+                float dl = first ? (mx > -1e30f ? mx : 0.f) : fmaxf(mx, 0.f);
+                first = false;
+                m_ref += dl;
+#pragma unroll
+                for (int r = 0; r < 16; ++r) { p0[r] -= dl; p1[r] -= dl; if (USE_NEGM) negm[r] = -m_ref; }
+                const float f = __builtin_amdgcn_exp2f(-dl);
+                l_run *= f;
+#pragma unroll
+                for (int b = 0; b < NB; ++b)
+#pragma unroll
+                    for (int r = 0; r < 16; ++r) O[b][r] *= f;
+            }
+            float ls0 = 0.f, ls1 = 0.f;
+#pragma unroll
+            for (int r = 0; r < 16; ++r) { p0[r] = __builtin_amdgcn_exp2f(p0[r]); p1[r] = __builtin_amdgcn_exp2f(p1[r]); }
+#pragma unroll
+            for (int r = 0; r < 16; r += 4) { ls0 += p0[r]; ls1 += p1[r]; ls0 += p0[r + 1]; ls1 += p1[r + 1]; ls0 += p0[r + 2]; ls1 += p1[r + 2]; ls0 += p0[r + 3]; ls1 += p1[r + 3]; asm volatile("" : "+v"(ls0), "+v"(ls1)); }
+            l_run += ls0 + ls1;
+            bf16x8 pw[4];
+            { u32x4 w;
+              w.x = pk2(p0[0], p0[1]); w.y = pk2(p0[2], p0[3]); w.z = pk2(p0[4], p0[5]); w.w = pk2(p0[6], p0[7]); pw[0] = __builtin_bit_cast(bf16x8, w);
+              w.x = pk2(p0[8], p0[9]); w.y = pk2(p0[10], p0[11]); w.z = pk2(p0[12], p0[13]); w.w = pk2(p0[14], p0[15]); pw[1] = __builtin_bit_cast(bf16x8, w);
+              w.x = pk2(p1[0], p1[1]); w.y = pk2(p1[2], p1[3]); w.z = pk2(p1[4], p1[5]); w.w = pk2(p1[6], p1[7]); pw[2] = __builtin_bit_cast(bf16x8, w);
+              w.x = pk2(p1[8], p1[9]); w.y = pk2(p1[10], p1[11]); w.z = pk2(p1[12], p1[13]); w.w = pk2(p1[14], p1[15]); pw[3] = __builtin_bit_cast(bf16x8, w); }
+#pragma unroll
+            for (int ks = 0; ks < 4; ++ks) {
+                s16x4 nlo[NB], nhi[NB];
+                if (ks < 3) {
+#pragma unroll
+                    for (int b = 0; b < NB; ++b) { nlo[b] = vtr(vb + (ks + 1) * 16 * VP + b * 64); nhi[b] = vtr(vb + ((ks + 1) * 16 + 8) * VP + b * 64); } }
+#pragma unroll
+                for (int b = 0; b < NB; ++b) { const bf16x8 vf = {vlo[b][0], vlo[b][1], vlo[b][2], vlo[b][3], vhi[b][0], vhi[b][1], vhi[b][2], vhi[b][3]};
+                    O[b] = __builtin_amdgcn_mfma_f32_32x32x16_bf16(vf, pw[ks], O[b], 0, 0, 0); }
+                if (ks < 3) {
+#pragma unroll
+                    for (int b = 0; b < NB; ++b) { vlo[b] = nlo[b]; vhi[b] = nhi[b]; } }
+            }
+        }
+}
+
 template <int MODE>
 __device__ __forceinline__ void attn_unit(LAS unsigned char* lds, const AUnit& U, const float* __restrict__ rel_bias) {
     constexpr int DQK = MODE == 0 ? 96 : 64, DV = MODE == 0 ? 64 : 128;
@@ -389,6 +492,9 @@
     const int lane = tid & 63, wid = __builtin_amdgcn_readfirstlane(tid >> 6), q = lane & 31, hi = lane >> 5;
     LAS float* btab = (LAS float*)(lds + BT_OFF);
     if (MODE != 0) { for (int i = tid; i < 257; i += 512) btab[i] = LOG2E * rel_bias[t5_bucket(i - 128) * 20 + U.bcol]; }
+    constexpr int POS_OFF = BT_OFF + 1040, TM_OFF = POS_OFF + 4 * SEQ;
+    LAS int* posl = (LAS int*)(lds + POS_OFF); LAS int* tml = (LAS int*)(lds + TM_OFF);
+    if (MODE == 1) { for (int i = tid; i < SEQ; i += 512) posl[i] = U.posk[i]; if (tid < 128) tml[tid] = U.tmm[tid]; }
     const bf16_t* src[3]; int dst[3];
     { const int row = tid >> 3, cc = tid & 7;
       src[0] = U.k + (long)row * U.ks + cc * 8 + (long)U.t0 * 64 * U.ks; dst[0] = K_OFF + row * KP + cc * 16;
@@ -413,7 +519,7 @@
         for (int o = 1; o < 32; o <<= 1) { qmin = min(qmin, __shfl_xor(qmin, o)); qmax = max(qmax, __shfl_xor(qmax, o)); } }
     const int tq = U.tq0 + wid * 32 + q;
     const int wt0 = (U.tq0 >> 6) + (wid >> 1) - 1, wt1 = wt0 + 2;
-    constexpr float THR = 8.f;
+    constexpr float THR = 8.f; constexpr bool USE_NEGM = MODE == 0;
     float m_ref = 0.f, l_run = 0.f; bool first = true;
     f32x16 negm;
 #pragma unroll
@@ -423,100 +529,30 @@
     for (int b = 0; b < NB; ++b)
 #pragma unroll
         for (int r = 0; r < 16; ++r) O[b][r] = 0.f;
-    u32x4 st[3];
-    st[0] = *(const u32x4*)src[0]; st[1] = *(const u32x4*)src[1]; st[2] = *(const u32x4*)src[2]; src[0] += step0; src[1] += step1; src[2] += step2;
-    *(LAS u32x4*)(lds + dst[0]) = st[0]; *(LAS u32x4*)(lds + dst[1]) = st[1]; if (s2ok) *(LAS u32x4*)(lds + dst[2]) = st[2];
+    u32x4 sa[3], sb[3];
+    const int nt = U.t1 - U.t0;
+#define ATT_LOAD(S) do { S[0] = *(const u32x4*)src[0]; S[1] = *(const u32x4*)src[1]; S[2] = *(const u32x4*)src[2]; src[0] += step0; src[1] += step1; src[2] += step2; } while (0)
+#define ATT_STORE(S, B) do { const int kb1_ = (B) * KBUF, vb1_ = (B) * VBUF; *(LAS u32x4*)(lds + dst[0] + kb1_) = S[0]; *(LAS u32x4*)(lds + dst[1] + vb1_) = S[1]; \
+        if (s2ok) *(LAS u32x4*)(lds + dst[2] + (MODE == 0 ? kb1_ : vb1_)) = S[2]; } while (0)
+#define ATT_TILE(B, T) attn_tile<MODE, NS, NB, KP, VP>(lds + K_OFF + (B) * KBUF, lds + V_OFF + (B) * VBUF, (T), qf, negm, m_ref, l_run, first, O, pq, qmin, qmax, tq, wt0, wt1, U.dil, btab, posl, tml, lane, q, hi)
+    ATT_LOAD(sa);
+    if (nt > 1) ATT_LOAD(sb);
+    ATT_STORE(sa, 0);
     __syncthreads();
-    for (int t = U.t0; t < U.t1; ++t) {
-        const int buf = (t - U.t0) & 1;
-        const bool more = t + 1 < U.t1;
-        if (more) { st[0] = *(const u32x4*)src[0]; st[1] = *(const u32x4*)src[1]; st[2] = *(const u32x4*)src[2]; src[0] += step0; src[1] += step1; src[2] += step2; }
-        if (MODE != 2 || (t >= wt0 && t <= wt1)) {
-            const LAS unsigned char* kb = lds + K_OFF + buf * KBUF + q * KP + hi * 16;
-            f32x16 p0, p1;
-            { bf16x8 ka[NS], kc[NS];
-#pragma unroll
-              for (int s = 0; s < NS; ++s) { ka[s] = *(const LAS bf16x8*)(kb + s * 32); kc[s] = *(const LAS bf16x8*)(kb + 32 * KP + s * 32); }
-              p0 = __builtin_amdgcn_mfma_f32_32x32x16_bf16(ka[0], qf[0], negm, 0, 0, 0);
-              p1 = __builtin_amdgcn_mfma_f32_32x32x16_bf16(kc[0], qf[0], negm, 0, 0, 0);
-#pragma unroll
-              for (int s = 1; s < NS; ++s) {
-                p0 = __builtin_amdgcn_mfma_f32_32x32x16_bf16(ka[s], qf[s], p0, 0, 0, 0);
-                p1 = __builtin_amdgcn_mfma_f32_32x32x16_bf16(kc[s], qf[s], p1, 0, 0, 0); } }
-            if (MODE == 0) asm volatile("s_nop 15\n\ts_nop 7" : "+v"(p0), "+v"(p1));
-            const LAS unsigned char* vb = lds + V_OFF + buf * VBUF + (4 * hi + ((lane & 15) >> 2)) * VP + ((lane >> 4) & 1) * 32 + (lane & 3) * 8;
-            s16x4 vlo[NB], vhi[NB];
-#pragma unroll
-            for (int b = 0; b < NB; ++b) { vlo[b] = vtr(vb + b * 64); vhi[b] = vtr(vb + 8 * VP + b * 64); }
-            if (MODE == 1) {
-                const int kmin = __builtin_amdgcn_readfirstlane(U.tmm[2 * t]), kmax = __builtin_amdgcn_readfirstlane(U.tmm[2 * t + 1]);
-                if (kmin - qmax >= 128) { const float c = btab[256];
-#pragma unroll
-                    for (int r = 0; r < 16; ++r) { p0[r] += c; p1[r] += c; } }
-                else if (kmax - qmin <= -128) { const float c = btab[0];
-#pragma unroll
-                    for (int r = 0; r < 16; ++r) { p0[r] += c; p1[r] += c; } }
-                else { const int pk = U.posk[64 * t + lane];
-#pragma unroll
-                    for (int r = 0; r < 16; ++r) { const int kv = crow(r, hi); const int a = __shfl(pk, kv), b = __shfl(pk, kv + 32);
-                        p0[r] += btab[clamp128(a - pq)]; p1[r] += btab[clamp128(b - pq)]; } }
-            }
-            if (MODE == 2) {
-#pragma unroll
-                for (int r = 0; r < 16; ++r) { const int rel0 = 64 * t + crow(r, hi) - tq, rel1 = rel0 + 32;
-                    const float b0 = btab[clamp128(rel0 * U.dil)], b1 = btab[clamp128(rel1 * U.dil)];
-                    p0[r] = (rel0 >= -64 && rel0 <= 64) ? p0[r] + b0 : -INFINITY;
-                    p1[r] = (rel1 >= -64 && rel1 <= 64) ? p1[r] + b1 : -INFINITY; }
-            }
-            float mx;
-            { float a = max3f(p0[0], p0[1], p1[0]), b = max3f(p0[2], p0[3], p1[1]); a = max3f(a, p1[2], p1[3]);
-#pragma unroll
-              for (int r = 4; r < 16; r += 4) { a = max3f(a, p0[r], p0[r + 1]); b = max3f(b, p0[r + 2], p0[r + 3]); a = max3f(a, p1[r], p1[r + 1]); b = max3f(b, p1[r + 2], p1[r + 3]); }
-              mx = xhalf_max(fmaxf(a, b)); }
-            if (first || __any(mx > THR)) {
-                float dl = first ? (mx > -1e30f ? mx : 0.f) : fmaxf(mx, 0.f);
-                first = false;
-                m_ref += dl;
-#pragma unroll
-                for (int r = 0; r < 16; ++r) { p0[r] -= dl; p1[r] -= dl; negm[r] = -m_ref; }
-                const float f = __builtin_amdgcn_exp2f(-dl);
-                l_run *= f;
-#pragma unroll
-                for (int b = 0; b < NB; ++b)
-#pragma unroll
-                    for (int r = 0; r < 16; ++r) O[b][r] *= f;
-            }
-            float ls0 = 0.f, ls1 = 0.f;
-#pragma unroll
-            for (int r = 0; r < 16; ++r) { p0[r] = __builtin_amdgcn_exp2f(p0[r]); p1[r] = __builtin_amdgcn_exp2f(p1[r]); }
-#pragma unroll
-            for (int r = 0; r < 16; r += 4) { ls0 += p0[r]; ls1 += p1[r]; ls0 += p0[r + 1]; ls1 += p1[r + 1]; ls0 += p0[r + 2]; ls1 += p1[r + 2]; ls0 += p0[r + 3]; ls1 += p1[r + 3]; asm volatile("" : "+v"(ls0), "+v"(ls1)); }
-            l_run += ls0 + ls1;
-            bf16x8 pw[4];
-            { u32x4 w;
-              w.x = pk2(p0[0], p0[1]); w.y = pk2(p0[2], p0[3]); w.z = pk2(p0[4], p0[5]); w.w = pk2(p0[6], p0[7]); pw[0] = __builtin_bit_cast(bf16x8, w);
-              w.x = pk2(p0[8], p0[9]); w.y = pk2(p0[10], p0[11]); w.z = pk2(p0[12], p0[13]); w.w = pk2(p0[14], p0[15]); pw[1] = __builtin_bit_cast(bf16x8, w);
-              w.x = pk2(p1[0], p1[1]); w.y = pk2(p1[2], p1[3]); w.z = pk2(p1[4], p1[5]); w.w = pk2(p1[6], p1[7]); pw[2] = __builtin_bit_cast(bf16x8, w);
-              w.x = pk2(p1[8], p1[9]); w.y = pk2(p1[10], p1[11]); w.z = pk2(p1[12], p1[13]); w.w = pk2(p1[14], p1[15]); pw[3] = __builtin_bit_cast(bf16x8, w); }
-#pragma unroll
-            for (int ks = 0; ks < 4; ++ks) {
-                s16x4 nlo[NB], nhi[NB];
-                if (ks < 3) {
-#pragma unroll
-                    for (int b = 0; b < NB; ++b) { nlo[b] = vtr(vb + (ks + 1) * 16 * VP + b * 64); nhi[b] = vtr(vb + ((ks + 1) * 16 + 8) * VP + b * 64); } }
-#pragma unroll
-                for (int b = 0; b < NB; ++b) { const bf16x8 vf = {vlo[b][0], vlo[b][1], vlo[b][2], vlo[b][3], vhi[b][0], vhi[b][1], vhi[b][2], vhi[b][3]};
-                    O[b] = __builtin_amdgcn_mfma_f32_32x32x16_bf16(vf, pw[ks], O[b], 0, 0, 0); }
-                if (ks < 3) {
-#pragma unroll
-                    for (int b = 0; b < NB; ++b) { vlo[b] = nlo[b]; vhi[b] = nhi[b]; } }
-            }
-        }
-        if (more) { const int kb1 = (buf ^ 1) * KBUF, vb1 = (buf ^ 1) * VBUF;
-            *(LAS u32x4*)(lds + dst[0] + kb1) = st[0]; *(LAS u32x4*)(lds + dst[1] + vb1) = st[1];
-            if (s2ok) *(LAS u32x4*)(lds + dst[2] + (MODE == 0 ? kb1 : vb1)) = st[2]; }
+    for (int i = 0; i < nt; i += 2) {
+        if (i + 2 < nt) ATT_LOAD(sa);
+        ATT_TILE(0, U.t0 + i);
+        if (i + 1 < nt) ATT_STORE(sb, 1);
         __syncthreads();
-    }
+        if (i + 1 >= nt) break;
+        if (i + 3 < nt) ATT_LOAD(sb);
+        ATT_TILE(1, U.t0 + i + 1);
+        if (i + 2 < nt) ATT_STORE(sa, 0);
+        __syncthreads();
+    }
+#undef ATT_LOAD
+#undef ATT_STORE
+#undef ATT_TILE
     const float m_run = m_ref;
     const float l_tot = xhalf_sum(l_run), inv = 1.f / l_tot;
     bf16_t* orow = U.o + (long)(wid * 32 + q) * U.os;
@@ -564,7 +600,7 @@
             transpose_item(p.in[I_WUKV] + (size_t)l * 128 * 1024, 1024, nb * 32, false, p.in[I_GKV] + l * 128, (bf16_t*)(ws + WS_WUKV), 128, nb * 32, kb * 64, scr, lane); continue; }
         r -= I_UKV;
         if (r < I_BR) { const int b = r / 256, r2 = r % 256, kb = r2 / 32, nb = r2 % 32;
-            transpose_item(p.in[I_WBR] + ((size_t)l * 3 + b) * 512 * 1024, 1024, nb * 32, false, nullptr, (bf16_t*)(ws + WS_WBR), 512, b * 1024 + nb * 32, kb * 64, scr, lane); continue; }
+            transpose_item(p.in[I_WBR] + (size_t)l * 3 * 512 * 1024, 1024, nb * 32, false, nullptr, (bf16_t*)(ws + WS_WBR), 1536, nb * 32, b * 512 + kb * 64, scr, lane); continue; }
         r -= I_BR;
         if (r < I_OUT) { const int kb = r / 32, nb = r % 32;
             transpose_item(p.in[I_WOUT] + (size_t)l * DM * DM, DM, nb * 32, false, nullptr, (bf16_t*)(ws + WS_WOUT), DM, nb * 32, kb * 64, scr, lane); continue; }
@@ -734,7 +770,7 @@
                         U.k = (const bf16_t*)(ws + WS_KV) + row0 * 1024 + h * 128; U.ks = 1024;
                         U.k2 = (const bf16_t*)(ws + WS_KR) + row0 * 32; U.k2s = 32;
                         U.v = (const bf16_t*)(ws + WS_KV) + row0 * 1024 + h * 128 + 64; U.vs = 1024;
-                        U.o = (bf16_t*)(ws + WS_OA) + (row0 + 256 * qb) * 512 + h * 64; U.os = 512;
+                        U.o = (bf16_t*)(ws + WS_OA) + (row0 + 256 * qb) * 1536 + h * 64; U.os = 1536;
                         U.t0 = 0; U.t1 = 64;
                         attn_unit<0>(lds, U, relb);
                     } else {
@@ -755,7 +791,7 @@
                 const float a1 = wave_sum(p.in[I_LQ1][l * 64 + lane] * p.in[I_LK1][l * 64 + lane]), a2 = wave_sum(p.in[I_LQ2][l * 64 + lane] * p.in[I_LK2][l * 64 + lane]);
                 const float lam_init = p.lam_init[l], lam = expf(a1) - expf(a2) + lam_init, osc = 1.f - lam_init;
                 const bf16_t* PB = (const bf16_t*)(ws + WS_PB); const float* LSE = (const float*)(ws + WS_LSE);
-                bf16_t* OB = (bf16_t*)(ws + WS_OA) + (size_t)MC * 512; bf16_t* OC = OB + (size_t)MC * 512;
+                bf16_t* OB = (bf16_t*)(ws + WS_OA) + 512; bf16_t* OC = OB + 512;
                 const float* gs = p.in[I_GDIFF] + l * 128 + (lane & 15) * 8;
                 const f32x4 gs0 = *(const f32x4*)gs, gs1 = *(const f32x4*)(gs + 4);
                 for (int r = gw; r < MC; r += NGW) {
@@ -768,7 +804,7 @@
                     u32x4 ob;
 #pragma unroll
                     for (int e = 0; e < 4; ++e) ob[e] = pk2(w0 * bflo(x0[e]) + w1 * bflo(x1[e]) + w2 * bflo(x2[e]), w0 * bfhi(x0[e]) + w1 * bfhi(x1[e]) + w2 * bfhi(x2[e]));
-                    *(u32x4*)(OB + (size_t)r * 512 + lane * 8) = ob;
+                    *(u32x4*)(OB + (size_t)r * 1536 + lane * 8) = ob;
                     const u32x4 c0 = *(const u32x4*)(XN + (size_t)r * 512 + lane * 8), c1 = *(const u32x4*)(XN + ((size_t)MC + r) * 512 + lane * 8);
                     float d[8]; float ss = 0.f;
 #pragma unroll
@@ -776,12 +812,12 @@
                     ss += __shfl_xor(ss, 1); ss += __shfl_xor(ss, 2); ss += __shfl_xor(ss, 4); ss += __shfl_xor(ss, 8);
                     const float rs = osc / sqrtf(ss * (1.f / 128.f) + EPS);
                     u32x4 oc; oc.x = pk2(d[0] * rs * gs0[0], d[1] * rs * gs0[1]); oc.y = pk2(d[2] * rs * gs0[2], d[3] * rs * gs0[3]); oc.z = pk2(d[4] * rs * gs1[0], d[5] * rs * gs1[1]); oc.w = pk2(d[6] * rs * gs1[2], d[7] * rs * gs1[3]);
-                    *(u32x4*)(OC + (size_t)r * 512 + lane * 8) = oc;
+                    *(u32x4*)(OC + (size_t)r * 1536 + lane * 8) = oc;
                 }
             }
             else if (kind == 4) {
-                pg8::Gemm g{(const bf16_t*)(ws + WS_OA), (const bf16_t*)(ws + WS_WBR), 3 * MC, 3 * DM, 512, 512, 512}; MergeOrder S{G, (int)blockIdx.x};
-                EpiMerge E{ws, XN}; pg8::gemm_phase<EpiMerge, MergeOrder, true, true>(lds, g, S, E);
+                pg8::Gemm g{(const bf16_t*)(ws + WS_OA), (const bf16_t*)(ws + WS_WBR), MC, DM, 1536, 1536, 1536}; pg8::StaticOrder S; S.init(MC, DM, G, (int)blockIdx.x);
+                EpiMerge E{ws, XN}; pg8::gemm_phase<EpiMerge, pg8::StaticOrder, true, true>(lds, g, S, E);
             }
             else if (kind == 5) {
                 pg8::Gemm g{XN, (const bf16_t*)(ws + WS_WOUT), MC, DM, DM, DM, DM}; pg8::StaticOrder S; S.init(MC, DM, G, (int)blockIdx.x);
```

After: 10.78 ms. -2.5%, faster.
